# Performance work log

Hardware: AMD Instinct MI355X
Metric: run time of the kernel (lower is better)

## Reference

```python
"""One inference step (prompt group + sample group, shared weights) of a 2-layer hybrid
autoregressive decoder trunk.

Layer i uses token mixer (i mod 2): even layers = causal multi-scale pooling mixer
(PoolFormer style, 4 channel groups, trailing windows 2/4/8/16, cumulative-sum form,
mean minus self, per-group linear map, per-channel scale); odd layers = sliding-window
(128) grouped-query attention with learned per-head sinks (gpt-oss style) and rotary
positions, computed in banded 128-query blocks. Every layer is a macaron sandwich:
  x += 1/2 * SwiGLU(RMSNorm(x)); x += Mixer(RMSNorm(x)); x += 1/2 * SwiGLU(RMSNorm(x))
followed at the end of the trunk by one final RMSNorm.

Inputs
  x_prompt   (BATCH, SEQ, D_MODEL)             positions 0..SEQ-1
  x_sample   (DEC_BATCH, DEC_SEQ, D_MODEL)     positions PAST_LEN..PAST_LEN+DEC_SEQ-1
  state_pool (N_POOL_LAYERS, DEC_BATCH, 15, D_MODEL)   last 15 normalised mixer-input rows
  cache_k    (N_ATTN_LAYERS, DEC_BATCH, 128, 4, 64)    last 128 rotated keys (window buffer)
  cache_v    (N_ATTN_LAYERS, DEC_BATCH, 128, 4, 64)    last 128 values (window buffer)
  weights (see setup_inputs)
Output tuple
  y_prompt        (BATCH, SEQ, D_MODEL)
  y_sample        (DEC_BATCH, DEC_SEQ, D_MODEL)
  new_pool_prompt (N_POOL_LAYERS, BATCH, 15, D_MODEL)
  new_pool_sample (N_POOL_LAYERS, DEC_BATCH, 15, D_MODEL)
  new_k_prompt    (N_ATTN_LAYERS, BATCH, 128, 4, 64)
  new_v_prompt    (N_ATTN_LAYERS, BATCH, 128, 4, 64)
  new_k_sample    (N_ATTN_LAYERS, DEC_BATCH, 128, 4, 64)
  new_v_sample    (N_ATTN_LAYERS, DEC_BATCH, 128, 4, 64)
with N_POOL_LAYERS = ceil(DEPTH/2), N_ATTN_LAYERS = floor(DEPTH/2).
"""
import jax, jax.numpy as jnp
from jax import lax

D_MODEL = 1024
BATCH = 8
SEQ = 2048
DEPTH = 2
DEC_BATCH = 128
DEC_SEQ = 8
PAST_LEN = 8192

N_MIXERS = 2
POOL_WINDOWS = (2, 4, 8, 16)
N_POOL_GROUPS = 4
POOL_GROUP_DIM = D_MODEL // N_POOL_GROUPS
POOL_PREFIX = max(POOL_WINDOWS) - 1
N_HEADS = 16
N_KV_HEADS = 4
HEAD_DIM = 64
GROUP = N_HEADS // N_KV_HEADS
WINDOW = 128
ROPE_THETA = 10000.0
D_FF = 2816
Q_DIM = N_HEADS * HEAD_DIM
KV_DIM = N_KV_HEADS * HEAD_DIM
QKV_DIM = Q_DIM + 2 * KV_DIM
RMS_EPS = 1e-6
NEG_INF = -1e30


def rmsnorm(x, g):
    xf = x.astype(jnp.float32)
    y = xf * lax.rsqrt(jnp.mean(xf * xf, axis=-1, keepdims=True) + RMS_EPS)
    return (y * g.astype(jnp.float32)).astype(x.dtype)


def half_ffn(x, g, w_in, w_out):
    h = rmsnorm(x, g) @ w_in
    gate, up = h[..., :D_FF], h[..., D_FF:]
    return x + 0.5 * ((jax.nn.silu(gate) * up) @ w_out)


def pool_mix(u, prefix, start_pos, w, scale):
    """Causal multi-scale pooling: per group mean over trailing window minus self.
    u (B,T,D) normalised input, prefix (B,15,D) previous rows, start_pos = position of u[:,0]."""
    T = u.shape[1]
    P = POOL_PREFIX
    ext = jnp.concatenate([prefix.astype(u.dtype), u], axis=1)
    c = jnp.cumsum(ext.astype(jnp.float32), axis=1)
    c = jnp.pad(c, ((0, 0), (1, 0), (0, 0)))
    n_seen = start_pos + jnp.arange(T) + 1
    outs = []
    for gi, wg in enumerate(POOL_WINDOWS):
        sl = slice(gi * POOL_GROUP_DIM, (gi + 1) * POOL_GROUP_DIM)
        s = c[:, P + 1:P + T + 1, sl] - c[:, P + 1 - wg:P + T + 1 - wg, sl]
        cnt = jnp.minimum(n_seen, wg).astype(jnp.float32)[:, None]
        p = s / cnt - u[..., sl].astype(jnp.float32)
        outs.append(jnp.einsum("btc,cd->btd", p, w[gi].astype(jnp.float32)))
    y = jnp.concatenate(outs, axis=-1) * scale.astype(jnp.float32)
    return y.astype(u.dtype), ext[:, -P:]


def rope(x, pos):
    half = HEAD_DIM // 2
    inv = ROPE_THETA ** (-jnp.arange(half, dtype=jnp.float32) / half)
    ang = pos.astype(jnp.float32)[:, None] * inv[None, :]
    cos = jnp.cos(ang)[:, None, :]
    sin = jnp.sin(ang)[:, None, :]
    xf = x.astype(jnp.float32)
    x1, x2 = xf[..., :half], xf[..., half:]
    return jnp.concatenate([x1 * cos - x2 * sin, x2 * cos + x1 * sin], axis=-1).astype(x.dtype)


def project_qkv(u, pos, w_qkv, b_qkv):
    h = u @ w_qkv + b_qkv
    lead = u.shape[:-1]
    q = h[..., :Q_DIM].reshape(*lead, N_HEADS, HEAD_DIM)
    k = h[..., Q_DIM:Q_DIM + KV_DIM].reshape(*lead, N_KV_HEADS, HEAD_DIM)
    v = h[..., Q_DIM + KV_DIM:].reshape(*lead, N_KV_HEADS, HEAD_DIM)
    return rope(q, pos), rope(k, pos), v


def band_mask(qpos, kpos):
    d = qpos[..., :, None] - kpos[..., None, :]
    return (d >= 0) & (d < WINDOW) & (kpos[..., None, :] >= 0)


def attend_with_sinks(q, k, v, mask, sinks):
    s = jnp.einsum("...qhgd,...khd->...hgqk", q, k).astype(jnp.float32) * (HEAD_DIM ** -0.5)
    s = jnp.where(mask, s, NEG_INF)
    sink = sinks.astype(jnp.float32).reshape(N_KV_HEADS, GROUP, 1, 1)
    m = jnp.maximum(jnp.max(s, axis=-1, keepdims=True), sink)
    e = jnp.exp(s - m)
    p = e / (jnp.sum(e, axis=-1, keepdims=True) + jnp.exp(sink - m))
    return jnp.einsum("...hgqk,...khd->...qhgd", p.astype(v.dtype), v)


def swa_prompt(u, w_qkv, b_qkv, w_o, b_o, sinks):
    B, T, _ = u.shape
    nb = T // WINDOW
    pos = jnp.arange(T)
    q, k, v = project_qkv(u, pos, w_qkv, b_qkv)
    qb = q.reshape(B, nb, WINDOW, N_KV_HEADS, GROUP, HEAD_DIM)
    pad = jnp.zeros((B, WINDOW, N_KV_HEADS, HEAD_DIM), k.dtype)
    kb = jnp.concatenate([pad, k], axis=1).reshape(B, nb + 1, WINDOW, N_KV_HEADS, HEAD_DIM)
    vb = jnp.concatenate([pad, v], axis=1).reshape(B, nb + 1, WINDOW, N_KV_HEADS, HEAD_DIM)
    kband = jnp.concatenate([kb[:, :-1], kb[:, 1:]], axis=2)
    vband = jnp.concatenate([vb[:, :-1], vb[:, 1:]], axis=2)
    qpos = pos.reshape(nb, WINDOW)
    kpos = jnp.arange(nb)[:, None] * WINDOW - WINDOW + jnp.arange(2 * WINDOW)[None, :]
    mask = band_mask(qpos, kpos)[None, :, None, None]
    o = attend_with_sinks(qb, kband, vband, mask, sinks).reshape(B, T, Q_DIM)
    return o @ w_o + b_o, k[:, -WINDOW:], v[:, -WINDOW:]


def swa_sample(u, k_buf, v_buf, w_qkv, b_qkv, w_o, b_o, sinks):
    B, T, _ = u.shape
    pos = PAST_LEN + jnp.arange(T)
    q, k, v = project_qkv(u, pos, w_qkv, b_qkv)
    kk = jnp.concatenate([k_buf.astype(k.dtype), k], axis=1)
    vv = jnp.concatenate([v_buf.astype(v.dtype), v], axis=1)
    kpos = PAST_LEN - WINDOW + jnp.arange(WINDOW + T)
    mask = band_mask(pos, kpos)[None, None, None]
    qg = q.reshape(B, T, N_KV_HEADS, GROUP, HEAD_DIM)
    o = attend_with_sinks(qg, kk, vv, mask, sinks).reshape(B, T, Q_DIM)
    return o @ w_o + b_o, kk[:, -WINDOW:], vv[:, -WINDOW:]


def setup_inputs(seed: int = 0) -> dict:
    key = jax.random.key(seed)
    ks = jax.random.split(key, 24)
    f32 = jnp.float32
    n_pool = (DEPTH + 1) // 2
    n_attn = DEPTH // 2
    nrm = lambda k, s: jax.random.normal(k, s, f32)
    return {
        "x_prompt": nrm(ks[0], (BATCH, SEQ, D_MODEL)),
        "x_sample": nrm(ks[1], (DEC_BATCH, DEC_SEQ, D_MODEL)),
        "state_pool": nrm(ks[2], (n_pool, DEC_BATCH, POOL_PREFIX, D_MODEL)),
        "cache_k": nrm(ks[3], (n_attn, DEC_BATCH, WINDOW, N_KV_HEADS, HEAD_DIM)),
        "cache_v": nrm(ks[4], (n_attn, DEC_BATCH, WINDOW, N_KV_HEADS, HEAD_DIM)),
        "norm_ffn1": 1.0 + 0.05 * nrm(ks[5], (DEPTH, D_MODEL)),
        "ffn1_w_in": nrm(ks[6], (DEPTH, D_MODEL, 2 * D_FF)) * D_MODEL ** -0.5,
        "ffn1_w_out": nrm(ks[7], (DEPTH, D_FF, D_MODEL)) * D_FF ** -0.5,
        "norm_mix": 1.0 + 0.05 * nrm(ks[8], (DEPTH, D_MODEL)),
        "norm_ffn2": 1.0 + 0.05 * nrm(ks[9], (DEPTH, D_MODEL)),
        "ffn2_w_in": nrm(ks[10], (DEPTH, D_MODEL, 2 * D_FF)) * D_MODEL ** -0.5,
        "ffn2_w_out": nrm(ks[11], (DEPTH, D_FF, D_MODEL)) * D_FF ** -0.5,
        "pool_w": nrm(ks[12], (n_pool, N_POOL_GROUPS, POOL_GROUP_DIM, POOL_GROUP_DIM)) * POOL_GROUP_DIM ** -0.5,
        "pool_scale": 1.0 + 0.05 * nrm(ks[13], (n_pool, D_MODEL)),
        "attn_w_qkv": nrm(ks[14], (n_attn, D_MODEL, QKV_DIM)) * D_MODEL ** -0.5,
        "attn_b_qkv": 0.02 * nrm(ks[15], (n_attn, QKV_DIM)),
        "attn_w_o": nrm(ks[16], (n_attn, Q_DIM, D_MODEL)) * Q_DIM ** -0.5,
        "attn_b_o": 0.02 * nrm(ks[17], (n_attn, D_MODEL)),
        "attn_sinks": nrm(ks[18], (n_attn, N_HEADS)),
        "norm_final": 1.0 + 0.05 * nrm(ks[19], (D_MODEL,)),
    }


def reference(x_prompt, x_sample, state_pool, cache_k, cache_v,
              norm_ffn1, ffn1_w_in, ffn1_w_out, norm_mix, norm_ffn2, ffn2_w_in, ffn2_w_out,
              pool_w, pool_scale, attn_w_qkv, attn_b_qkv, attn_w_o, attn_b_o, attn_sinks,
              norm_final):
    xp, xs = x_prompt, x_sample
    pool_p, pool_s, kp_l, vp_l, ks_l, vs_l = [], [], [], [], [], []
    for i in range(DEPTH):
        xp = half_ffn(xp, norm_ffn1[i], ffn1_w_in[i], ffn1_w_out[i])
        xs = half_ffn(xs, norm_ffn1[i], ffn1_w_in[i], ffn1_w_out[i])
        up = rmsnorm(xp, norm_mix[i])
        us = rmsnorm(xs, norm_mix[i])
        j = i // N_MIXERS
        if i % N_MIXERS == 0:
            zeros = jnp.zeros((up.shape[0], POOL_PREFIX, D_MODEL), up.dtype)
            yp, sp = pool_mix(up, zeros, 0, pool_w[j], pool_scale[j])
            ys, ss = pool_mix(us, state_pool[j], PAST_LEN, pool_w[j], pool_scale[j])
            pool_p.append(sp)
            pool_s.append(ss)
        else:
            yp, kp, vp = swa_prompt(up, attn_w_qkv[j], attn_b_qkv[j], attn_w_o[j], attn_b_o[j], attn_sinks[j])
            ys, kn, vn = swa_sample(us, cache_k[j], cache_v[j], attn_w_qkv[j], attn_b_qkv[j],
                                    attn_w_o[j], attn_b_o[j], attn_sinks[j])
            kp_l.append(kp)
            vp_l.append(vp)
            ks_l.append(kn)
            vs_l.append(vn)
        xp = xp + yp
        xs = xs + ys
        xp = half_ffn(xp, norm_ffn2[i], ffn2_w_in[i], ffn2_w_out[i])
        xs = half_ffn(xs, norm_ffn2[i], ffn2_w_in[i], ffn2_w_out[i])
    y_prompt = rmsnorm(xp, norm_final)
    y_sample = rmsnorm(xs, norm_final)
    new_pool_prompt = jnp.stack(pool_p)
    new_pool_sample = jnp.stack(pool_s)
    new_k_prompt = jnp.stack(kp_l)
    new_v_prompt = jnp.stack(vp_l)
    new_k_sample = jnp.stack(ks_l)
    new_v_sample = jnp.stack(vs_l)
    return (y_prompt, y_sample, new_pool_prompt, new_pool_sample,
            new_k_prompt, new_v_prompt, new_k_sample, new_v_sample)
```

## Files before the change

### kernel.hip

```cpp
#include <hip/hip_runtime.h>
#include <cstdio>
#include <cstdint>

#ifndef PHMASK
#define PHMASK 127
#endif
#ifndef MK_ONE_LAUNCH
#define MK_ONE_LAUNCH 1
#endif

constexpr int DM = 1024, DFF = 2816, NPB = 8, TPS = 2048, MP = NPB * TPS, NSB = 128, TSS = 8, MS = NSB * TSS, MT = MP + MS;
constexpr int QKVN = 1536, NHEAD = 16, NKV = 4, HD = 64, KVD = 256;
constexpr int PAST = 8192;
constexpr float RMS_EPS = 1e-6f;
constexpr float LOG2E = 1.4426950408889634f;
constexpr float QSCALE = 0.125f * LOG2E;
constexpr size_t O_Y = 0;
constexpr size_t O_POOLP = (size_t)MT * DM;
constexpr size_t O_POOLS = O_POOLP + (size_t)NPB * 15 * DM;
constexpr size_t O_KP = O_POOLS + (size_t)NSB * 15 * DM;
constexpr size_t O_VP = O_KP + (size_t)NPB * 128 * KVD;
constexpr size_t O_KS = O_VP + (size_t)NPB * 128 * KVD;
constexpr size_t O_VS = O_KS + (size_t)NSB * 128 * KVD;
constexpr size_t O_END = O_VS + (size_t)NSB * 128 * KVD;

namespace pg8 {
#define PG8_LAS __attribute__((address_space(3)))
typedef unsigned short bf16_t;
typedef short bf16x8 __attribute__((ext_vector_type(8)));
typedef float f32x4 __attribute__((ext_vector_type(4)));
typedef float f32x2 __attribute__((ext_vector_type(2)));
typedef unsigned u32x4 __attribute__((ext_vector_type(4)));
typedef unsigned u32x2 __attribute__((ext_vector_type(2)));
constexpr int BM = 256, BK = 64, HALF = 128, HTB = HALF * BK * 2, STAGE_BYTES = 8 * HTB, NXCD = 8, WGM = 8;

__host__ __device__ __forceinline__ int lds_byte(int r, int c) { const int st = (r >> 4) * 2 + (c >> 5), rr = r & 15, cc = c & 31, ob = rr * 64 + cc * 2; return st * 1024 + (ob ^ (((ob >> 9) & 1) << 5)); }
__host__ __device__ __forceinline__ void stage_rc(int b, int& R, int& C) { const int st = b / 1024, sb = b % 1024, swz = sb ^ (((sb >> 9) & 1) << 5); R = (st >> 1) * 16 + swz / 64; C = (st & 1) * 32 + (swz % 64) / 2; }
__host__ __device__ __forceinline__ int perm32(int rho) { const int n = rho >> 4, i = rho & 15; return 8 * (i >> 2) + 4 * n + (i & 3); }

struct Unit { int pm, pn; };
struct Gemm { const bf16_t* A; const bf16_t* Bt; int M, N, K, lda, ldb, a_pn_cols; };

struct StaticOrder {
    int nM, nN, nwg, G, c;
    __host__ __device__ void init(int M, int N, int G_, int c_) { nM = M / BM; nN = N / BM; nwg = nM * nN; G = G_; c = c_; }
    __host__ __device__ bool next(int i, Unit& u) const {
        const long L = (long)i * G + c; if (L >= nwg) return false;
        int wgid = (int)L; { const int q = nwg / NXCD, r = nwg % NXCD, xcd = wgid % NXCD, off = wgid / NXCD; wgid = (xcd < r ? xcd * (q + 1) : r * (q + 1) + (xcd - r) * q) + off; }
        const int nig = WGM * nN, gid = wgid / nig, fm = gid * WGM, gsz = (nM - fm) < WGM ? (nM - fm) : WGM;
        u.pm = fm + ((wgid % nig) % gsz); u.pn = (wgid % nig) / gsz; return true;
    }
    __device__ __forceinline__ void a_ready(const Unit&) const {}
    __device__ __forceinline__ void done(const Unit&) const {}
};

__device__ __forceinline__ unsigned cvt_pk_bf16(float lo, float hi) { unsigned r; asm volatile("v_cvt_pk_bf16_f32 %0, %1, %2" : "=v"(r) : "v"(lo), "v"(hi)); return r; }

__device__ __forceinline__ float row_rstd(const float* ssq, int row) {
    const f32x4* p = (const f32x4*)(ssq + (size_t)row * 16);
    const f32x4 a = p[0], b = p[1], c = p[2], d = p[3];
    const float s = (((a[0] + a[1]) + (a[2] + a[3])) + ((b[0] + b[1]) + (b[2] + b[3]))) + (((c[0] + c[1]) + (c[2] + c[3])) + ((d[0] + d[1]) + (d[2] + d[3])));
    return 1.0f / sqrtf(s * (1.0f / DM) + RMS_EPS);
}

struct EpiSwiglu {
    static constexpr bool PERM = true, AFTER_DRAIN = false;
    bf16_t* H; const float* ssq;
    __device__ __forceinline__ void operator()(const f32x4 (&acc)[2][2][4][2], const Unit& u, int wr, int wc, int fr, int fq) const {
        const int row0 = u.pm * BM + wr * 64 + fr, col0 = u.pn * HALF + wc * 32 + 8 * fq;
#pragma unroll
        for (int ai = 0; ai < 2; ++ai)
#pragma unroll
            for (int m = 0; m < 4; ++m) {
                const int row = row0 + ai * HALF + m * 16;
                const float rs = row_rstd(ssq, row);
                unsigned w[4];
#pragma unroll
                for (int n = 0; n < 2; ++n) {
                    float o[4];
#pragma unroll
                    for (int i = 0; i < 4; ++i) { const float g = acc[ai][0][m][n][i] * rs, up = acc[ai][1][m][n][i] * rs;
                        const float e = __builtin_amdgcn_exp2f(-g * LOG2E); o[i] = g * __builtin_amdgcn_rcpf(1.0f + e) * up; }
                    w[2 * n] = cvt_pk_bf16(o[0], o[1]); w[2 * n + 1] = cvt_pk_bf16(o[2], o[3]);
                }
                *(u32x4*)(H + (size_t)row * DFF + col0) = (u32x4){w[0], w[1], w[2], w[3]};
                if (m & 1) asm volatile("" ::: "memory");
            }
    }
};
struct EpiRes {
    static constexpr bool PERM = false, AFTER_DRAIN = false;
    const float* xold_lo; const float* xold_hi; float* xnew; bf16_t* xb; float* ssq; const float* bias;
    __device__ __forceinline__ void operator()(const f32x4 (&acc)[2][2][4][2], const Unit& u, int wr, int wc, int fr, int fq) const {
        const int row0 = u.pm * BM + wr * 64 + fr, col0 = u.pn * BM + wc * 32 + 4 * fq;
        f32x4 bv[2][2];
#pragma unroll
        for (int bj = 0; bj < 2; ++bj)
#pragma unroll
            for (int n = 0; n < 2; ++n) bv[bj][n] = bias ? *(const f32x4*)(bias + col0 + bj * HALF + n * 16) : (f32x4){0.f, 0.f, 0.f, 0.f};
#pragma unroll
        for (int ai = 0; ai < 2; ++ai)
#pragma unroll
            for (int m = 0; m < 4; ++m) {
                const int row = row0 + ai * HALF + m * 16;
                const float* xo = (row < MP) ? xold_lo + (size_t)row * DM + col0 : xold_hi + (size_t)(row - MP) * DM + col0;
                float* xn = xnew + (size_t)row * DM + col0; bf16_t* xbp = xb + (size_t)row * DM + col0;
                float s = 0.f;
#pragma unroll
                for (int bj = 0; bj < 2; ++bj)
#pragma unroll
                    for (int n = 0; n < 2; ++n) {
                        const f32x4 v = *(const f32x4*)(xo + bj * HALF + n * 16) + acc[ai][bj][m][n] + bv[bj][n];
                        *(f32x4*)(xn + bj * HALF + n * 16) = v;
                        *(u32x2*)(xbp + bj * HALF + n * 16) = (u32x2){cvt_pk_bf16(v[0], v[1]), cvt_pk_bf16(v[2], v[3])};
                        s += (v[0] * v[0] + v[1] * v[1]) + (v[2] * v[2] + v[3] * v[3]);
                    }
                s += __shfl_xor(s, 16); s += __shfl_xor(s, 32);
                if (fq == 0) ssq[(size_t)row * 16 + u.pn * 4 + wc] = s;
                asm volatile("" ::: "memory");
            }
    }
};
struct EpiQKV {
    static constexpr bool PERM = true, AFTER_DRAIN = false;
    bf16_t* Q; bf16_t* K; bf16_t* V; const float* ssq; const float* bias; const float* rope; float* out;
    __device__ __forceinline__ void operator()(const f32x4 (&acc)[2][2][4][2], const Unit& u, int wr, int wc, int fr, int fq) const {
        const int row0 = u.pm * BM + wr * 64 + fr, pn = u.pn, dd0 = 8 * fq, nat0 = pn * 256 + wc * 64 + dd0;
        f32x4 bv[2][2];
#pragma unroll
        for (int bj = 0; bj < 2; ++bj)
#pragma unroll
            for (int n = 0; n < 2; ++n) bv[bj][n] = *(const f32x4*)(bias + nat0 + bj * 32 + 4 * n);
#pragma unroll
        for (int ai = 0; ai < 2; ++ai)
#pragma unroll
            for (int m = 0; m < 4; ++m) {
                const int row = row0 + ai * HALF + m * 16;
                const float rs = row_rstd(ssq, row);
                f32x4 v[2][2];
#pragma unroll
                for (int bj = 0; bj < 2; ++bj)
#pragma unroll
                    for (int n = 0; n < 2; ++n) v[bj][n] = acc[ai][bj][m][n] * rs + bv[bj][n];
                if (pn < 5) {
                    const int pidx = (row < MP) ? (row & (TPS - 1)) : TPS + ((row - MP) & (TSS - 1));
                    const f32x4* rp = (const f32x4*)(rope + ((size_t)pidx * 32 + dd0) * 2);
#pragma unroll
                    for (int n = 0; n < 2; ++n) {
                        const f32x4 cs0 = rp[2 * n], cs1 = rp[2 * n + 1];
                        const float c[4] = {cs0[0], cs0[2], cs1[0], cs1[2]}, s[4] = {cs0[1], cs0[3], cs1[1], cs1[3]};
                        const f32x4 x1 = v[0][n], x2 = v[1][n];
#pragma unroll
                        for (int i = 0; i < 4; ++i) { v[0][n][i] = x1[i] * c[i] - x2[i] * s[i]; v[1][n][i] = x2[i] * c[i] + x1[i] * s[i]; }
                    }
                }
                if (pn < 4) {
#pragma unroll
                    for (int bj = 0; bj < 2; ++bj) { const f32x4 a = v[bj][0] * QSCALE, b = v[bj][1] * QSCALE;
                        *(u32x4*)(Q + (size_t)row * DM + nat0 + bj * 32) = (u32x4){cvt_pk_bf16(a[0], a[1]), cvt_pk_bf16(a[2], a[3]), cvt_pk_bf16(b[0], b[1]), cvt_pk_bf16(b[2], b[3])}; }
                } else {
                    bf16_t* kv = (pn == 4) ? K : V;
                    const int c0 = wc * 64 + dd0;
#pragma unroll
                    for (int bj = 0; bj < 2; ++bj) { const f32x4 a = v[bj][0], b = v[bj][1];
                        *(u32x4*)(kv + (size_t)row * KVD + c0 + bj * 32) = (u32x4){cvt_pk_bf16(a[0], a[1]), cvt_pk_bf16(a[2], a[3]), cvt_pk_bf16(b[0], b[1]), cvt_pk_bf16(b[2], b[3])}; }
                    float* dst = nullptr;
                    if (row < MP) { const int t = row & (TPS - 1); if (t >= TPS - 128) dst = out + ((pn == 4) ? O_KP : O_VP) + ((size_t)(row >> 11) * 128 + (t - (TPS - 128))) * KVD + c0; }
                    else { const int r = row - MP; dst = out + ((pn == 4) ? O_KS : O_VS) + ((size_t)(r >> 3) * 128 + 120 + (r & 7)) * KVD + c0; }
                    if (dst) {
#pragma unroll
                        for (int bj = 0; bj < 2; ++bj)
#pragma unroll
                            for (int n = 0; n < 2; ++n) *(f32x4*)(dst + bj * 32 + 4 * n) = v[bj][n];
                    }
                }
                asm volatile("" ::: "memory");
            }
    }
};

template <class Epi, class Sched, bool ALIGN_EPI = false, bool SP2 = false>
__device__ __forceinline__ void gemm_phase(PG8_LAS unsigned char* lds, const Gemm g, const Sched& S, const Epi& E, const int tid) {
    const int wid = __builtin_amdgcn_readfirstlane(tid >> 6), lane = tid & 63, wr = wid >> 2, wc = wid & 3, fr = lane & 15, fq = lane >> 4;
    const int K = g.K, nt = K / BK;
    unsigned voffA[2], voffB[2];
#pragma unroll
    for (int i = 0; i < 2; ++i) { int R, C; stage_rc(tid * 16 + i * 8192, R, C); const int Rb = Epi::PERM ? ((R & ~31) + perm32(R & 31)) : R;
        voffA[i] = (unsigned)(R * g.lda + C) * 2u; voffB[i] = (unsigned)(Rb * g.ldb + C) * 2u; }
    const size_t kstep = (size_t)(BK * 2);
    const size_t hstepA = (size_t)HALF * g.lda * 2, hstepB = (size_t)HALF * g.ldb * 2;
    const size_t tstepA = 2 * hstepA, tstepB = 2 * hstepB;
    const size_t pnA = (size_t)g.a_pn_cols * 2;
    const unsigned ldsw = (unsigned)wid * 1024u;
    const int aoff = lds_byte(wr * 64 + fr, fq * 8), boff = lds_byte(wc * 32 + fr, fq * 8);
#define PG8_SA(b, h) (((b) * 2 + (h)) * HTB)
#define PG8_SB(b, h) ((4 + (b) * 2 + (h)) * HTB)
#define PG8_STAGE(bufoff, gbase, voff) do { _Pragma("unroll") for (int _i = 0; _i < 2; ++_i) \
        __builtin_amdgcn_global_load_lds((const unsigned*)((const char*)(gbase) + (voff)[_i]), (PG8_LAS unsigned*)(lds + (bufoff) + ldsw + _i * 8192), 16, 0, 0); } while (0)
#define PG8_LDA(dst, b, h) do { _Pragma("unroll") for (int m = 0; m < 4; ++m) _Pragma("unroll") for (int k = 0; k < 2; ++k) dst[m][k] = *(const PG8_LAS bf16x8*)(lds + PG8_SA(b, h) + aoff + m * 2048 + k * 1024); } while (0)
#define PG8_LDB(dst, b, h) do { _Pragma("unroll") for (int n = 0; n < 2; ++n) _Pragma("unroll") for (int k = 0; k < 2; ++k) dst[n][k] = *(const PG8_LAS bf16x8*)(lds + PG8_SB(b, h) + boff + n * 2048 + k * 1024); } while (0)
#define PG8_MMA(ai, bj, At, Bt) do { __builtin_amdgcn_s_setprio(1); _Pragma("unroll") for (int m = 0; m < 4; ++m) _Pragma("unroll") for (int n = 0; n < 2; ++n) _Pragma("unroll") for (int k = 0; k < 2; ++k) \
        acc[ai][bj][m][n] = __builtin_amdgcn_mfma_f32_16x16x32_bf16(Bt[n][k], At[m][k], acc[ai][bj][m][n], 0, 0, 0); __builtin_amdgcn_s_setprio(0); } while (0)
#define PG8_WAIT_V(n) asm volatile("s_waitcnt vmcnt(" #n ")" ::: "memory")
#define PG8_WAIT_L(n) asm volatile("s_waitcnt lgkmcnt(" #n ")" ::: "memory")
#define PG8_BAR __builtin_amdgcn_s_barrier()
#define PG8_SCHED __builtin_amdgcn_sched_barrier(0)
    Unit cur, nxt; int ui = 0;
    if (!S.next(0, cur)) return;
    f32x4 acc[2][2][4][2];
#pragma unroll
    for (int a = 0; a < 2; ++a)
#pragma unroll
        for (int b = 0; b < 2; ++b)
#pragma unroll
            for (int m = 0; m < 4; ++m)
#pragma unroll
                for (int n = 0; n < 2; ++n) acc[a][b][m][n] = (f32x4){0.f, 0.f, 0.f, 0.f};
    bf16x8 At[4][2], B0[2][2], B1[2][2];
    const char* cA = (const char*)g.A + (size_t)cur.pm * tstepA + (size_t)cur.pn * pnA; const char* cB = (const char*)g.Bt + (size_t)cur.pn * tstepB;
    S.a_ready(cur);
    if constexpr (SP2) {
        PG8_STAGE(PG8_SB(0, 0), cB, voffB); PG8_STAGE(PG8_SB(0, 1), cB + hstepB, voffB); PG8_STAGE(PG8_SA(0, 0), cA, voffA); PG8_STAGE(PG8_SA(0, 1), cA + hstepA, voffA);
        if (wr == 1) PG8_BAR;
        PG8_WAIT_V(2); PG8_BAR;
        PG8_STAGE(PG8_SB(1, 0), cB + kstep, voffB); PG8_STAGE(PG8_SA(1, 0), cA + kstep, voffA); PG8_STAGE(PG8_SB(1, 1), cB + hstepB + kstep, voffB);
        PG8_WAIT_V(6); PG8_BAR;
    } else {
        PG8_STAGE(PG8_SB(0, 0), cB, voffB); PG8_STAGE(PG8_SA(0, 0), cA, voffA); PG8_STAGE(PG8_SB(0, 1), cB + hstepB, voffB); PG8_STAGE(PG8_SA(0, 1), cA + hstepA, voffA);
        if (wr == 1) PG8_BAR;
        PG8_WAIT_V(4); PG8_BAR;
        PG8_STAGE(PG8_SB(1, 0), cB + kstep, voffB); PG8_STAGE(PG8_SA(1, 0), cA + kstep, voffA); PG8_STAGE(PG8_SB(1, 1), cB + hstepB + kstep, voffB);
        PG8_WAIT_V(6); PG8_BAR;
    }
    for (;;) {
        const bool has_next = S.next(ui + 1, nxt);
        const char* nA = has_next ? (const char*)g.A + (size_t)nxt.pm * tstepA + (size_t)nxt.pn * pnA : cA; const char* nB = has_next ? (const char*)g.Bt + (size_t)nxt.pn * tstepB : cB;
        for (int t = 0; t < nt; t += 2) {
            const bool last = (t == nt - 2);
            const char* a1 = cA + (size_t)(t + 1) * kstep;
            const char* a2 = last ? nA : cA + (size_t)(t + 2) * kstep; const char* b2 = last ? nB : cB + (size_t)(t + 2) * kstep;
            const char* a3 = a2 + kstep; const char* b3 = b2 + kstep;
            if (last && has_next) S.a_ready(nxt);
            if constexpr (SP2) {
            PG8_LDB(B0, 0, 0); PG8_LDB(B1, 0, 1); PG8_SCHED; PG8_LDA(At, 0, 0); PG8_STAGE(PG8_SA(1, 1), a1 + hstepA, voffA);
            PG8_WAIT_V(8); PG8_WAIT_L(0); PG8_BAR; PG8_MMA(0, 0, At, B0); PG8_MMA(0, 1, At, B1); PG8_BAR; PG8_SCHED;
            PG8_LDA(At, 0, 1); PG8_STAGE(PG8_SB(0, 0), b2, voffB); PG8_STAGE(PG8_SB(0, 1), b2 + hstepB, voffB); PG8_STAGE(PG8_SA(0, 0), a2, voffA);
            PG8_WAIT_V(8); PG8_WAIT_L(0); PG8_BAR; PG8_MMA(1, 0, At, B0); PG8_MMA(1, 1, At, B1); PG8_BAR; PG8_SCHED;
            PG8_LDB(B0, 1, 0); PG8_LDB(B1, 1, 1); PG8_SCHED; PG8_LDA(At, 1, 0); PG8_STAGE(PG8_SA(0, 1), a2 + hstepA, voffA);
            PG8_WAIT_V(8); PG8_WAIT_L(0); PG8_BAR; PG8_MMA(0, 0, At, B0); PG8_MMA(0, 1, At, B1); PG8_BAR; PG8_SCHED;
            PG8_LDA(At, 1, 1); PG8_STAGE(PG8_SB(1, 0), b3, voffB); PG8_STAGE(PG8_SB(1, 1), b3 + hstepB, voffB); PG8_STAGE(PG8_SA(1, 0), a3, voffA);
            PG8_WAIT_V(8); PG8_WAIT_L(0); PG8_BAR; PG8_MMA(1, 0, At, B0); PG8_MMA(1, 1, At, B1); PG8_BAR; PG8_SCHED;
            } else {
            PG8_LDB(B0, 0, 0); PG8_SCHED; PG8_LDA(At, 0, 0); PG8_STAGE(PG8_SA(1, 1), a1 + hstepA, voffA);
            PG8_WAIT_L(8); PG8_BAR; PG8_WAIT_L(0); PG8_MMA(0, 0, At, B0); PG8_BAR; PG8_SCHED;
            PG8_LDB(B1, 0, 1); PG8_STAGE(PG8_SB(0, 0), b2, voffB);
            PG8_BAR; PG8_WAIT_L(0); PG8_MMA(0, 1, At, B1); PG8_BAR;
            PG8_LDA(At, 0, 1); PG8_STAGE(PG8_SA(0, 0), a2, voffA);
            PG8_BAR; PG8_WAIT_L(0); PG8_MMA(1, 0, At, B0); PG8_BAR; PG8_SCHED;
            PG8_STAGE(PG8_SB(0, 1), b2 + hstepB, voffB);
            PG8_WAIT_V(6); PG8_BAR; PG8_MMA(1, 1, At, B1); PG8_BAR;
            PG8_LDB(B0, 1, 0); PG8_SCHED; PG8_LDA(At, 1, 0); PG8_STAGE(PG8_SA(0, 1), a2 + hstepA, voffA);
            PG8_WAIT_L(8); PG8_BAR; PG8_WAIT_L(0); PG8_MMA(0, 0, At, B0); PG8_BAR; PG8_SCHED;
            PG8_LDB(B1, 1, 1); PG8_STAGE(PG8_SB(1, 0), b3, voffB);
            PG8_BAR; PG8_WAIT_L(0); PG8_MMA(0, 1, At, B1); PG8_BAR;
            PG8_LDA(At, 1, 1); PG8_STAGE(PG8_SA(1, 0), a3, voffA);
            PG8_BAR; PG8_WAIT_L(0); PG8_MMA(1, 0, At, B0); PG8_BAR; PG8_SCHED;
            PG8_STAGE(PG8_SB(1, 1), b3 + hstepB, voffB);
            PG8_WAIT_V(6); PG8_BAR; PG8_MMA(1, 1, At, B1); PG8_BAR;
            }
        }
        if constexpr (ALIGN_EPI) { if (wr == 0) PG8_BAR; }
        if constexpr (!Epi::AFTER_DRAIN) { int le = lane; asm volatile("" : "+v"(le)); E(acc, cur, wr, wc, le & 15, le >> 4); S.done(cur); }
        if (!has_next) break;
#pragma unroll
        for (int a = 0; a < 2; ++a)
#pragma unroll
            for (int b = 0; b < 2; ++b)
#pragma unroll
                for (int m = 0; m < 4; ++m)
#pragma unroll
                    for (int n = 0; n < 2; ++n) acc[a][b][m][n] = (f32x4){0.f, 0.f, 0.f, 0.f};
        cur = nxt; cA = nA; cB = nB; ++ui;
        if constexpr (ALIGN_EPI) { if (wr == 1) PG8_BAR; }
    }
    PG8_WAIT_V(0);
    if constexpr (!ALIGN_EPI) { if (wr == 0) PG8_BAR; }
    PG8_BAR;
#undef PG8_SA
#undef PG8_SB
#undef PG8_STAGE
#undef PG8_LDA
#undef PG8_LDB
#undef PG8_MMA
#undef PG8_WAIT_V
#undef PG8_WAIT_L
#undef PG8_BAR
#undef PG8_SCHED
}
}

#define GAS __attribute__((address_space(1)))
#define LAS __attribute__((address_space(3)))
typedef unsigned short bf16;
typedef unsigned v4u __attribute__((ext_vector_type(4)));
typedef unsigned v2u __attribute__((ext_vector_type(2)));
typedef float f32x4 __attribute__((ext_vector_type(4)));
typedef float f32x2 __attribute__((ext_vector_type(2)));
typedef float f32x16 __attribute__((ext_vector_type(16)));
typedef short bf16x8 __attribute__((ext_vector_type(8)));
typedef short s16x4 __attribute__((ext_vector_type(4)));
typedef GAS unsigned gu32;
#define RLX_AGENT __ATOMIC_RELAXED, __HIP_MEMORY_SCOPE_AGENT
#define LDS_WAIT() asm volatile("s_waitcnt lgkmcnt(0)" ::: "memory")
#define VM_WAIT() asm volatile("s_waitcnt vmcnt(0)" ::: "memory")
__device__ __forceinline__ unsigned f2bf(float f) { unsigned u = __builtin_bit_cast(unsigned, f); return (u + 0x7fffu + ((u >> 16) & 1u)) >> 16; }
__device__ __forceinline__ unsigned pk2(float lo, float hi) { return f2bf(lo) | (f2bf(hi) << 16); }
__device__ __forceinline__ float bf2f(unsigned short b) { return __builtin_bit_cast(float, (unsigned)b << 16); }

constexpr int NWAVES = 8;
constexpr size_t MiB = 1u << 20;
constexpr size_t WS_CTL = 0, CTL_ZERO_BYTES = 64 * 1024;
constexpr size_t WS_ROPE = 1 * MiB;
constexpr size_t WS_SSQ = 2 * MiB;
constexpr size_t WS_WQKV = 4 * MiB, WS_WO = 7 * MiB, WS_WPOOL = 9 * MiB;
constexpr size_t WS_W1 = 10 * MiB, W1_BYTES = (size_t)2 * DFF * DM * 2;
constexpr size_t WS_W2 = 54 * MiB, W2_BYTES = (size_t)DM * DFF * 2;
constexpr size_t WS_XB = 76 * MiB;
constexpr size_t WS_H = 110 * MiB;
constexpr size_t WS_P = WS_H, WS_Q = WS_H, WS_O = WS_H + 34 * MiB, WS_K = WS_H + 68 * MiB, WS_V = WS_H + 77 * MiB;
constexpr size_t WS_END = 204 * MiB;
static_assert(WS_W1 + 4 * W1_BYTES <= WS_W2 && WS_W2 + 4 * W2_BYTES <= WS_XB && WS_XB + (size_t)MT * DM * 2 <= WS_H && WS_H + (size_t)MT * DFF * 2 <= WS_END, "ws map");
static_assert(WS_V + (size_t)MT * KVD * 2 <= WS_END && WS_K + (size_t)MT * KVD * 2 <= WS_V && WS_O + (size_t)MT * DM * 2 <= WS_K, "ws map 2");
constexpr int CW_BAR = 4096;
constexpr int RING_OFF = 0, RING_BYTES = 131072;
constexpr int LDSCTL_OFF = RING_BYTES, MISC_OFF = LDSCTL_OFF + 320;
constexpr int LDS_BYTES = 147456;

#define XB_TMO      128
#define XB_XCNT(j)  (256  + 64 * (j))
#define XB_XSUB(j)  (1280 + 64 * (j))
#define XB_XGEN(j)  (2304 + 64 * (j))
#define XB_TOP      3328
#define XB_TOPGEN   3392
#define XCD_BAR_WORDS 3456
#define XB_SPIN_CAP (1u << 18)
__device__ __forceinline__ unsigned xb_ld(unsigned* p)              { return __hip_atomic_load(p, __ATOMIC_RELAXED, __HIP_MEMORY_SCOPE_AGENT); }
__device__ __forceinline__ unsigned xb_add(unsigned* p, unsigned v) { return __hip_atomic_fetch_add(p, v, __ATOMIC_RELAXED, __HIP_MEMORY_SCOPE_AGENT); }
__device__ __forceinline__ unsigned xb_xcc_id() { return (unsigned)__builtin_amdgcn_s_getreg((3 << 11) | 20) & 0xFu; }
#define XB_SPIN(cond, bar) do { unsigned _sp = 0; while (cond) { __builtin_amdgcn_s_sleep(1); \
    if ((++_sp & 255u) == 0u) { if (xb_ld(&(bar)[XB_TMO])) break; if (_sp > XB_SPIN_CAP) { atomicAdd(&(bar)[XB_TMO], 1u); break; } } } } while (0)
struct XcdBarrier { unsigned* bar; unsigned x; volatile LAS unsigned* st; };
__device__ __forceinline__ XcdBarrier xcd_barrier_post(unsigned* bar, volatile LAS unsigned* st) {
    XcdBarrier b; b.bar = bar; b.x = xb_xcc_id(); b.st = st;
    if (threadIdx.x == 0) (void)xb_add(&bar[XB_XCNT(b.x)], 1u);
    return b;
}
__device__ __forceinline__ void xcd_barrier_complete(unsigned* bar, unsigned x, unsigned& nloc, unsigned& nx) {
    const unsigned G = gridDim.x * gridDim.y * gridDim.z;
    unsigned sum, cnt, mine, sp = 0u;
    for (;;) {
        sum = 0u; cnt = 0u; mine = 0u;
#pragma unroll
        for (unsigned j = 0; j < 16; ++j) { const unsigned c = xb_ld(&bar[XB_XCNT(j)]); sum += c; cnt += (c > 0u) ? 1u : 0u; mine = (j == x) ? c : mine; }
        if (sum == G) break;
        __builtin_amdgcn_s_sleep(1);
        if ((++sp & 255u) == 0u) { if (xb_ld(&bar[XB_TMO])) break; if (sp > XB_SPIN_CAP) { atomicAdd(&bar[XB_TMO], 1u); break; } }
    }
    nloc = mine > 0u ? mine : 1u; nx = cnt > 0u ? cnt : 1u;
}
__device__ __forceinline__ void xcd_barrier(const XcdBarrier& b) {
    asm volatile("s_waitcnt vmcnt(0)" ::: "memory");
    __syncthreads();
    if (threadIdx.x == 0) {
        unsigned* bar = b.bar;
        __builtin_amdgcn_s_waitcnt(0);
        unsigned nloc = b.st[0], nx = b.st[1];
        if (nloc == 0u) { xcd_barrier_complete(bar, b.x, nloc, nx); b.st[0] = nloc; b.st[1] = nx; }
        const unsigned old = xb_add(&bar[XB_XSUB(b.x)], 1u);
        const unsigned gen = old / nloc;
        if (old + 1u == (gen + 1u) * nloc) {
            __builtin_amdgcn_fence(__ATOMIC_RELEASE, "agent");
            asm volatile("s_waitcnt vmcnt(0)" ::: "memory");
            const unsigned og = xb_add(&bar[XB_TOP], 1u);
            const unsigned tg = og / nx;
            if (og + 1u == (tg + 1u) * nx) xb_add(&bar[XB_TOPGEN], 1u);
            else XB_SPIN(xb_ld(&bar[XB_TOPGEN]) == tg, bar);
            __builtin_amdgcn_fence(__ATOMIC_ACQUIRE, "agent");
            xb_add(&bar[XB_XGEN(b.x)], 1u);
            asm volatile("s_waitcnt vmcnt(0)" ::: "memory");
        } else {
            XB_SPIN(xb_ld(&bar[XB_XGEN(b.x)]) == gen, bar);
            __builtin_amdgcn_fence(__ATOMIC_ACQUIRE, "agent");
            asm volatile("s_waitcnt vmcnt(0)" ::: "memory");
        }
    }
    __syncthreads();
}

struct Frame {
    LAS unsigned char* lds;
    int tid, lane, wave, vcu, G;
};
__device__ __forceinline__ float wave_sum(float v) {
#pragma unroll
    for (int o = 1; o < 64; o <<= 1) v += __shfl_xor(v, o);
    return v;
}

__device__ __forceinline__ void transpose_item(const float* W, int ldw, bf16* WT, int K, int drow0, int scol0, int k0, const float* kscale, const float* nscale, float cscale, LAS float* scr, int lane) {
    const float ns = nscale ? nscale[drow0 + (lane & 31)] * cscale : cscale;
#pragma unroll 8
    for (int i = 0; i < 32; ++i) { const int kk = 2 * i + (lane >> 5); float w = W[(size_t)(k0 + kk) * ldw + scol0 + (lane & 31)] * ns; if (kscale) w *= kscale[k0 + kk]; scr[kk * 33 + (lane & 31)] = w; }
    LDS_WAIT(); asm volatile("" ::: "memory");
    const int c = lane & 7;
#pragma unroll
    for (int j = 0; j < 4; ++j) { const int n = (lane >> 3) + 8 * j; const LAS float* s = scr + (8 * c) * 33 + n;
        v4u o; o.x = pk2(s[0 * 33], s[1 * 33]); o.y = pk2(s[2 * 33], s[3 * 33]); o.z = pk2(s[4 * 33], s[5 * 33]); o.w = pk2(s[6 * 33], s[7 * 33]);
        *(GAS v4u*)(WT + (size_t)(drow0 + n) * K + k0 + 8 * c) = o; }
    LDS_WAIT(); asm volatile("" ::: "memory");
}
struct Ptrs {
    const float *xp, *xs, *spool, *ck, *cv, *n1, *w1in, *w1out, *nmix, *n2, *w2in, *w2out, *poolw, *pscale, *wqkv, *bqkv, *wo, *bo, *sinks, *nfin;
    float* out; unsigned char* ws;
};
__device__ __forceinline__ void p0_prologue(const Frame& F, const Ptrs& P) {
    LAS float* scr = (LAS float*)(F.lds + RING_OFF + F.wave * 16384);
    const int gw = F.vcu * NWAVES + F.wave, NGW = F.G * NWAVES;
    constexpr int I_W1 = (DM / 64) * (2 * DFF / 32), I_W2 = (DFF / 64) * (DM / 32), I_FFN = I_W1 + I_W2;
    constexpr int I_QKV = (DM / 64) * (QKVN / 32), I_WO = (DM / 64) * (DM / 32), I_POOL = 4 * 4 * 8;
    constexpr int NITEMS = 4 * I_FFN + I_QKV + I_WO + I_POOL;
    for (int it = gw; it < NITEMS; it += NGW) {
        int r = it;
        if (r < 4 * I_FFN) {
            const int f = r / I_FFN; r -= f * I_FFN; const int layer = f >> 1, second = f & 1;
            const float* win = (second ? P.w2in : P.w1in) + (size_t)layer * DM * 2 * DFF;
            const float* wout = (second ? P.w2out : P.w1out) + (size_t)layer * DFF * DM;
            const float* gn = (second ? P.n2 : P.n1) + layer * DM;
            if (r < I_W1) { const int nblk = 2 * DFF / 32, kb = r / nblk, nb = r % nblk, j = 32 * nb;
                const int scol = ((j >> 7) & 1) * DFF + (j >> 8) * 128 + (j & 127);
                transpose_item(win, 2 * DFF, (bf16*)(P.ws + WS_W1 + f * W1_BYTES), DM, j, scol, 64 * kb, gn, nullptr, 1.0f, scr, F.lane);
            } else { r -= I_W1; const int nblk = DM / 32, kb = r / nblk, nb = r % nblk;
                transpose_item(wout, DM, (bf16*)(P.ws + WS_W2 + f * W2_BYTES), DFF, 32 * nb, 32 * nb, 64 * kb, nullptr, nullptr, 0.5f, scr, F.lane); }
            continue;
        }
        r -= 4 * I_FFN;
        if (r < I_QKV) { const int nblk = QKVN / 32, kb = r / nblk, nb = r % nblk, j = 32 * nb;
            const int scol = (j >> 8) * 256 + ((j >> 5) & 3) * 64 + ((j >> 7) & 1) * 32;
            transpose_item(P.wqkv, QKVN, (bf16*)(P.ws + WS_WQKV), DM, j, scol, 64 * kb, P.nmix + DM, nullptr, 1.0f, scr, F.lane); continue; }
        r -= I_QKV;
        if (r < I_WO) { const int nblk = DM / 32, kb = r / nblk, nb = r % nblk;
            transpose_item(P.wo, DM, (bf16*)(P.ws + WS_WO), DM, 32 * nb, 32 * nb, 64 * kb, nullptr, nullptr, 1.0f, scr, F.lane); continue; }
        r -= I_WO;
        { const int gi = r >> 5, kb = (r >> 3) & 3, nb = r & 7;
            transpose_item(P.poolw + (size_t)gi * 65536, 256, (bf16*)(P.ws + WS_WPOOL), 256, gi * 256 + 32 * nb, 32 * nb, 64 * kb, nullptr, P.pscale, 1.0f, scr, F.lane); }
    }
    {
        float* rope = (float*)(P.ws + WS_ROPE);
        const double r1 = 1.0 / sqrt(sqrt(sqrt(10.0)));
        for (int e = (F.vcu * NWAVES * 64) + F.tid; e < (TPS + TSS) * 32; e += F.G * NWAVES * 64) {
            const int pidx = e >> 5, d = e & 31; const int pos = pidx < TPS ? pidx : PAST + (pidx - TPS);
            double inv = 1.0; for (int i = 0; i < d; ++i) inv *= r1;
            double turns = (double)pos * inv * 0.15915494309189535; turns -= floor(turns);
            const float a = (float)(turns * 6.283185307179586);
            rope[2 * e] = cosf(a); rope[2 * e + 1] = sinf(a);
        }
    }
    {
        bf16* XB = (bf16*)(P.ws + WS_XB); float* SSQ = (float*)(P.ws + WS_SSQ);
        for (int m = gw; m < MT; m += NGW) {
            const float* xrow = (m < MP) ? P.xp + (size_t)m * DM : P.xs + (size_t)(m - MP) * DM;
            const GAS f32x4* xr = (const GAS f32x4*)xrow + F.lane;
            f32x4 v[4]; float s = 0.f;
#pragma unroll
            for (int j = 0; j < 4; ++j) { v[j] = xr[64 * j]; s += (v[j][0] * v[j][0] + v[j][1] * v[j][1]) + (v[j][2] * v[j][2] + v[j][3] * v[j][3]); }
            s = wave_sum(s);
            GAS unsigned long long* o8 = (GAS unsigned long long*)(XB + (size_t)m * DM) + F.lane;
#pragma unroll
            for (int j = 0; j < 4; ++j) o8[64 * j] = (unsigned long long)pk2(v[j][0], v[j][1]) | ((unsigned long long)pk2(v[j][2], v[j][3]) << 32);
            if (F.lane < 16) SSQ[(size_t)m * 16 + F.lane] = (F.lane == 0) ? s : 0.f;
        }
    }
}

template <int WG, int NROWS>
__device__ __forceinline__ void pool_rows(const float* X, int r0, int tpos0, const float* hist_raw  , bool hist_x, const LAS float* rs  ,
                                          f32x2 g, int c0, bf16* Pm, float* np_out  , int np_t0) {
    f32x2 h[16];
#pragma unroll
    for (int k = 0; k < 16; ++k) h[k] = (f32x2){0.f, 0.f};
    if (hist_x) {
#pragma unroll
        for (int k = 1; k < 16; ++k) { const f32x2 x = *(const f32x2*)(X + (size_t)(r0 - 16 + k) * DM + c0); h[k] = x * rs[k - 1] * g; }
    } else if (hist_raw) {
#pragma unroll
        for (int k = 1; k < 16; ++k) h[k] = *(const f32x2*)(hist_raw + (size_t)(k - 1) * DM + c0);
    }
    for (int blk = 0; blk < (NROWS + 15) / 16; ++blk) {
#pragma unroll
        for (int k = 0; k < 16; ++k) {
            if (blk * 16 + k < NROWS) {
                const int lr = blk * 16 + k, row = r0 + lr, tpos = tpos0 + lr;
                const f32x2 x = *(const f32x2*)(X + (size_t)row * DM + c0);
                const f32x2 u = x * rs[15 + lr] * g;
                h[k] = u;
                f32x2 s = u;
#pragma unroll
                for (int j = 1; j < WG; ++j) s += h[(k - j) & 15];
                const int cnt = (tpos + 1 < WG) ? tpos + 1 : WG;
                const f32x2 p = s * (1.0f / (float)cnt) - u;
                *(unsigned*)(Pm + (size_t)row * DM + c0) = pk2(p[0], p[1]);
                if (tpos >= np_t0) *(f32x2*)(np_out + (size_t)(tpos - np_t0) * DM + c0) = u;
            }
        }
    }
}
template <int NROWS>
__device__ __forceinline__ void pool_unit(const Frame& F, const Ptrs& P, int r0, int tpos0, const float* hist_raw, bool hist_x, float* np_out, int np_t0) {
    const float* X = P.out + O_Y; const float* SSQ = (const float*)(P.ws + WS_SSQ); bf16* Pm = (bf16*)(P.ws + WS_P);
    LAS float* rs = (LAS float*)(F.lds + RING_OFF);
    __syncthreads();
    if (F.tid < 15 + NROWS) { const int row = r0 - 15 + F.tid; rs[F.tid] = (F.tid >= 15 || hist_x) ? pg8::row_rstd(SSQ, row) : 0.f; }
    __syncthreads();
    const int c0 = 2 * F.tid; const f32x2 g = *(const f32x2*)(P.nmix + c0);
    const int gi = F.tid >> 7;
    if (gi == 0) pool_rows<2, NROWS>(X, r0, tpos0, hist_raw, hist_x, rs, g, c0, Pm, np_out, np_t0);
    else if (gi == 1) pool_rows<4, NROWS>(X, r0, tpos0, hist_raw, hist_x, rs, g, c0, Pm, np_out, np_t0);
    else if (gi == 2) pool_rows<8, NROWS>(X, r0, tpos0, hist_raw, hist_x, rs, g, c0, Pm, np_out, np_t0);
    else pool_rows<16, NROWS>(X, r0, tpos0, hist_raw, hist_x, rs, g, c0, Pm, np_out, np_t0);
}
__device__ __forceinline__ void pool_phase(const Frame& F, const Ptrs& P) {
    for (int u = F.vcu; u < MP / 64; u += F.G) {
        const int r0 = u * 64, b = r0 >> 11, t0 = r0 & (TPS - 1);
        pool_unit<64>(F, P, r0, t0, nullptr, t0 > 0, P.out + O_POOLP + (size_t)b * 15 * DM, TPS - 15);
    }
    for (int b = F.vcu; b < NSB; b += F.G) {
        const float* sp = P.spool + (size_t)b * 15 * DM; float* np = P.out + O_POOLS + (size_t)b * 15 * DM;
        for (int e = F.tid; e < 7 * DM / 4; e += NWAVES * 64) ((f32x4*)np)[e] = ((const f32x4*)(sp + 8 * DM))[e];
        pool_unit<8>(F, P, MP + b * TSS, PAST, sp, false, np, PAST - 7);
    }
}

namespace att {
constexpr int LDS_K = 0, LDS_V = 3 * 8192, LDS_WS = 6 * 8192, LDS_OST = LDS_WS + NWAVES * 256, LDS_TOTAL = LDS_OST + NWAVES * 4096;
__device__ __forceinline__ int crow(int r, int hi) { return (r & 3) + 8 * (r >> 2) + 4 * hi; }
__device__ __forceinline__ unsigned cvtpk_s(float lo, float hi) { typedef float f2 __attribute__((ext_vector_type(2))); typedef __bf16 b2 __attribute__((ext_vector_type(2))); f2 v = {lo, hi}; b2 b = __builtin_convertvector(v, b2); return __builtin_bit_cast(unsigned, b); }
typedef short v4i16_t __attribute__((ext_vector_type(4)));
__device__ __forceinline__ s16x4 vtr(const LAS unsigned char* p) { return __builtin_bit_cast(s16x4, __builtin_amdgcn_ds_read_tr16_b64_v4i16((LAS v4i16_t*)p)); }
constexpr float NEG = -1.0e30f;

struct Soft { v4u pa[5][2]; float l; };
__device__ __forceinline__ void softmax5(f32x16 (&sc)[5], float sk, Soft& R) {
    float m = sk;
#pragma unroll
    for (int i = 0; i < 5; ++i)
#pragma unroll
        for (int r = 0; r < 16; ++r) m = fmaxf(m, sc[i][r]);
    { auto rr = __builtin_amdgcn_permlane32_swap(__float_as_uint(m), __float_as_uint(m), false, false); m = fmaxf(__uint_as_float(rr[0]), __uint_as_float(rr[1])); }
    float l = 0.f;
#pragma unroll
    for (int i = 0; i < 5; ++i) {
#pragma unroll
        for (int r = 0; r < 16; ++r) { const float p = __builtin_amdgcn_exp2f(sc[i][r] - m); sc[i][r] = p; l += p; }
#pragma unroll
        for (int s = 0; s < 2; ++s) R.pa[i][s] = (v4u){cvtpk_s(sc[i][8 * s + 0], sc[i][8 * s + 1]), cvtpk_s(sc[i][8 * s + 2], sc[i][8 * s + 3]), cvtpk_s(sc[i][8 * s + 4], sc[i][8 * s + 5]), cvtpk_s(sc[i][8 * s + 6], sc[i][8 * s + 7])};
    }
    { auto rr = __builtin_amdgcn_permlane32_swap(__float_as_uint(l), __float_as_uint(l), false, false); l = __uint_as_float(rr[0]) + __uint_as_float(rr[1]); }
    R.l = l + __builtin_amdgcn_exp2f(sk - m);
}

__device__ __forceinline__ void prompt_unit(const Frame& F, int b, int kvh, int qb, const bf16* Q, const bf16* K, const bf16* V, bf16* O, const float* sinks) {
    const int lane = F.lane, wid = F.wave, r32 = lane & 31, hi = lane >> 5;
    LAS unsigned char* lds = F.lds + RING_OFF;
    const int q0 = qb * 64, jmin = (qb >= 2) ? 0 : 2 - qb;
    const long rowbase = (long)b * TPS;
    __syncthreads();
#pragma unroll
    for (int j = 0; j < 3; ++j) if (j >= jmin) {
        const long kr0 = rowbase + q0 - 128 + 64 * j;
        const v4u kv = *(const v4u*)(K + (kr0 + lane) * KVD + kvh * 64 + wid * 8);
        *(LAS v4u*)(lds + LDS_K + j * 8192 + wid * 1024 + lane * 16) = kv;
        const v4u vv = *(const v4u*)(V + (kr0 + 16 * (wid & 3) + (lane >> 2)) * KVD + kvh * 64 + (wid >> 2) * 32 + (lane & 3) * 8);
        *(LAS v4u*)(lds + LDS_V + j * 8192 + wid * 1024 + lane * 16) = vv;
    }
    const int g = wid >> 1, half = wid & 1, h = 4 * kvh + g;
    const bf16* Qw = Q + (rowbase + q0 + 32 * half) * DM + h * HD;
    bf16x8 qr[4];
#pragma unroll
    for (int d0 = 0; d0 < 4; ++d0) qr[d0] = *(const bf16x8*)(Qw + (long)r32 * DM + d0 * 16 + hi * 8);
    const float sk = sinks[h] * LOG2E;
    __syncthreads();
    f32x16 sc[5];
#pragma unroll
    for (int i = 0; i < 5; ++i) {
        const int kb = half + i, tile = kb >> 1, p = kb & 1;
        if (tile >= jmin) {
            const LAS unsigned char* kp = lds + LDS_K + tile * 8192 + p * 512 + hi * 1024 + r32 * 16;
            f32x16 a = {};
#pragma unroll
            for (int d0 = 0; d0 < 4; ++d0) a = __builtin_amdgcn_mfma_f32_32x32x16_bf16(*(const LAS bf16x8*)(kp + d0 * 2048), qr[d0], a, 0, 0, 0);
            sc[i] = a;
        } else {
#pragma unroll
            for (int r = 0; r < 16; ++r) sc[i][r] = NEG;
        }
    }
#pragma unroll
    for (int r = 0; r < 16; ++r) { const int kk = crow(r, hi); if (!(kk > r32)) sc[0][r] = NEG; if (!(kk <= r32)) sc[4][r] = NEG; }
    Soft S; softmax5(sc, sk, S);
    f32x16 o[2]; o[0] = f32x16{}; o[1] = f32x16{};
#pragma unroll
    for (int i = 0; i < 5; ++i) {
        const int kb = half + i, tile = kb >> 1, p = kb & 1;
        if (tile >= jmin) {
            const LAS unsigned char* vp = lds + LDS_V + tile * 8192 + ((lane >> 4) & 1) * 32 + (lane & 3) * 8 + (4 * hi + ((lane & 15) >> 2)) * 64;
#pragma unroll
            for (int s = 0; s < 2; ++s)
#pragma unroll
                for (int d0 = 0; d0 < 2; ++d0) {
                    const s16x4 lo = vtr(vp + d0 * 4096 + (2 * p + s) * 1024), hh = vtr(vp + d0 * 4096 + (2 * p + s) * 1024 + 512);
                    const bf16x8 vf = (bf16x8){lo[0], lo[1], lo[2], lo[3], hh[0], hh[1], hh[2], hh[3]};
                    o[d0] = __builtin_amdgcn_mfma_f32_32x32x16_bf16(__builtin_bit_cast(bf16x8, S.pa[i][s]), vf, o[d0], 0, 0, 0);
                }
        }
    }
    LAS float* wsf = (LAS float*)(lds + LDS_WS) + wid * 64;
    if (hi == 0) wsf[r32] = S.l;
    LDS_WAIT();
    LAS bf16* stg = (LAS bf16*)(lds + LDS_OST) + wid * 2048;
#pragma unroll
    for (int r = 0; r < 16; ++r) { const int orow = crow(r, hi); const float rl = __builtin_amdgcn_rcpf(wsf[orow]);
#pragma unroll
        for (int d0 = 0; d0 < 2; ++d0) stg[orow * 64 + d0 * 32 + r32] = (bf16)f2bf(o[d0][r] * rl); }
    LDS_WAIT();
    bf16* Ow = O + (rowbase + q0 + 32 * half) * DM + h * HD;
#pragma unroll
    for (int i = 0; i < 4; ++i) { const int row = i * 8 + (lane >> 3), ch = lane & 7; const v4u v = *(const LAS v4u*)(stg + row * 64 + ch * 8); *(v4u*)(Ow + (long)row * DM + ch * 8) = v; }
}

__device__ __forceinline__ void sample_unit(int lane, int b, int kvh, const bf16* Q, const bf16* Kn, const bf16* Vn, const float* ck, const float* cv, bf16* O, const float* sinks, LAS float* wsf) {
    const int r32 = lane & 31, hi = lane >> 5, qi = r32 & 7, h = 4 * kvh + (r32 >> 3);
    const long qrow = (long)MP + b * TSS + qi;
    bf16x8 qr[4];
#pragma unroll
    for (int d0 = 0; d0 < 4; ++d0) qr[d0] = *(const bf16x8*)(Q + qrow * DM + h * HD + d0 * 16 + hi * 8);
    const float sk = sinks[h] * LOG2E;
    f32x16 sc[5];
#pragma unroll
    for (int blk = 0; blk < 4; ++blk) {
        f32x16 a = {};
        const float* kp = ck + ((size_t)(b * 128 + 32 * blk + r32) * NKV + kvh) * HD + hi * 8;
#pragma unroll
        for (int d0 = 0; d0 < 4; ++d0) { const f32x4 x0 = *(const f32x4*)(kp + d0 * 16), x1 = *(const f32x4*)(kp + d0 * 16 + 4);
            const v4u kw = (v4u){cvtpk_s(x0[0], x0[1]), cvtpk_s(x0[2], x0[3]), cvtpk_s(x1[0], x1[1]), cvtpk_s(x1[2], x1[3])};
            a = __builtin_amdgcn_mfma_f32_32x32x16_bf16(__builtin_bit_cast(bf16x8, kw), qr[d0], a, 0, 0, 0); }
        sc[blk] = a;
    }
    {
        f32x16 a = {};
        const bf16* kp = Kn + ((long)MP + b * TSS + (r32 & 7)) * KVD + kvh * HD + hi * 8;
#pragma unroll
        for (int d0 = 0; d0 < 4; ++d0) { v4u kw = *(const v4u*)(kp + d0 * 16); if (r32 >= 8) kw = (v4u){0u, 0u, 0u, 0u};
            a = __builtin_amdgcn_mfma_f32_32x32x16_bf16(__builtin_bit_cast(bf16x8, kw), qr[d0], a, 0, 0, 0); }
        sc[4] = a;
    }
#pragma unroll
    for (int blk = 0; blk < 5; ++blk)
#pragma unroll
        for (int r = 0; r < 16; ++r) { const int j = 32 * blk + crow(r, hi); if (!(j >= qi + 1 && j <= 128 + qi)) sc[blk][r] = NEG; }
    Soft S; softmax5(sc, sk, S);
    f32x16 o[2]; o[0] = f32x16{}; o[1] = f32x16{};
#pragma unroll
    for (int blk = 0; blk < 4; ++blk)
#pragma unroll
        for (int s = 0; s < 2; ++s)
#pragma unroll
            for (int d0 = 0; d0 < 2; ++d0) {
                float vv[8];
#pragma unroll
                for (int jj = 0; jj < 8; ++jj) { const int key = 32 * blk + 16 * s + 8 * (jj >> 2) + 4 * hi + (jj & 3); vv[jj] = cv[((size_t)(b * 128 + key) * NKV + kvh) * HD + d0 * 32 + r32]; }
                const v4u vw = (v4u){cvtpk_s(vv[0], vv[1]), cvtpk_s(vv[2], vv[3]), cvtpk_s(vv[4], vv[5]), cvtpk_s(vv[6], vv[7])};
                o[d0] = __builtin_amdgcn_mfma_f32_32x32x16_bf16(__builtin_bit_cast(bf16x8, S.pa[blk][s]), __builtin_bit_cast(bf16x8, vw), o[d0], 0, 0, 0);
            }
#pragma unroll
    for (int d0 = 0; d0 < 2; ++d0) {
        unsigned short e[4];
#pragma unroll
        for (int jj = 0; jj < 4; ++jj) e[jj] = Vn[((long)MP + b * TSS + 4 * hi + jj) * KVD + kvh * HD + d0 * 32 + r32];
        const v4u vw = (v4u){(unsigned)e[0] | ((unsigned)e[1] << 16), (unsigned)e[2] | ((unsigned)e[3] << 16), 0u, 0u};
        o[d0] = __builtin_amdgcn_mfma_f32_32x32x16_bf16(__builtin_bit_cast(bf16x8, S.pa[4][0]), __builtin_bit_cast(bf16x8, vw), o[d0], 0, 0, 0);
    }
    if (hi == 0) wsf[r32] = S.l;
    LDS_WAIT();
#pragma unroll
    for (int r = 0; r < 16; ++r) { const int q = crow(r, hi); const float rl = __builtin_amdgcn_rcpf(wsf[q]);
        bf16* orow = O + ((long)MP + b * TSS + (q & 7)) * DM + (4 * kvh + (q >> 3)) * HD + r32;
#pragma unroll
        for (int d0 = 0; d0 < 2; ++d0) orow[d0 * 32] = (bf16)f2bf(o[d0][r] * rl); }
    LDS_WAIT();
}

__device__ __forceinline__ void attn_phase(const Frame& F, const Ptrs& P) {
    const bf16* Q = (const bf16*)(P.ws + WS_Q); const bf16* K = (const bf16*)(P.ws + WS_K); const bf16* V = (const bf16*)(P.ws + WS_V); bf16* O = (bf16*)(P.ws + WS_O);
    constexpr int NPU = NPB * NKV * 32;
    const int per = (NPU + F.G - 1) / F.G;
    for (int i = 0; i < per; ++i) { const int u = F.vcu * per + i; if (u < NPU) prompt_unit(F, u >> 7, (u >> 5) & 3, u & 31, Q, K, V, O, P.sinks); }
    __syncthreads();
    LAS float* wsf = (LAS float*)(F.lds + RING_OFF + LDS_WS) + F.wave * 64;
    const int gw = F.vcu * NWAVES + F.wave, NGW = F.G * NWAVES;
    for (int u = gw; u < NSB * NKV; u += NGW) sample_unit(F.lane, u >> 2, u & 3, Q, K, V, P.ck, P.cv, O, P.sinks, wsf);
    {
        constexpr int PER_B = 120 * KVD / 4;
        const int gt = F.vcu * NWAVES * 64 + F.tid, NT = F.G * NWAVES * 64;
        for (int e = gt; e < 2 * NSB * PER_B; e += NT) {
            const int which = e / (NSB * PER_B), r = e - which * (NSB * PER_B), b = r / PER_B, w = r - b * PER_B;
            const f32x4* src = (const f32x4*)(which ? P.cv : P.ck) + (size_t)b * (128 * KVD / 4) + (8 * KVD / 4) + w;
            f32x4* dst = (f32x4*)(P.out + (which ? O_VS : O_KS)) + (size_t)b * (128 * KVD / 4) + w;
            *dst = *src;
        }
    }
}
}

__device__ __forceinline__ void final_phase(const Frame& F, const Ptrs& P) {
    float* X = P.out + O_Y; const float* SSQ = (const float*)(P.ws + WS_SSQ);
    const int gw = F.vcu * NWAVES + F.wave, NGW = F.G * NWAVES;
    f32x4 gv[4];
#pragma unroll
    for (int j = 0; j < 4; ++j) gv[j] = ((const f32x4*)P.nfin)[64 * j + F.lane];
    for (int m = gw; m < MT; m += NGW) {
        const float rs = pg8::row_rstd(SSQ, m);
        f32x4* xr = (f32x4*)(X + (size_t)m * DM) + F.lane;
#pragma unroll
        for (int j = 0; j < 4; ++j) xr[64 * j] = xr[64 * j] * rs * gv[j];
    }
}

constexpr int NPHASES = 15;
struct Args { const float* in[20]; float* out; unsigned char* ws; int ph_lo, ph_hi; };
__global__ void __launch_bounds__(NWAVES * 64, 2) mk_fwd(Args args) {
    extern __shared__ __attribute__((aligned(16))) unsigned char lds_raw[];
    {
        LAS unsigned char* l0 = (LAS unsigned char*)lds_raw;
        for (int u = threadIdx.x; u < (LDS_BYTES - LDSCTL_OFF) / 4; u += NWAVES * 64) ((LAS unsigned*)(l0 + LDSCTL_OFF))[u] = 0u;
        __syncthreads();
    }
    const int lo = args.ph_lo, hi = args.ph_hi;
    XcdBarrier bar; bar.bar = (unsigned*)(args.ws + WS_CTL) + CW_BAR; bar.x = 0; bar.st = nullptr;
    if (hi - lo > 1) bar = xcd_barrier_post((unsigned*)(args.ws + WS_CTL) + CW_BAR, (volatile LAS unsigned*)((LAS unsigned char*)lds_raw + MISC_OFF) + 8);
    for (int ph = lo; ph < hi; ++ph) {
        int tid = threadIdx.x; asm volatile("" : "+v"(tid));
        int bx = blockIdx.x, G = gridDim.x; asm volatile("" : "+s"(bx), "+s"(G));
        const __attribute__((address_space(4))) Args* ap = (const __attribute__((address_space(4))) Args*)__builtin_amdgcn_kernarg_segment_ptr(); asm volatile("" : "+s"(ap));
        Frame F;
        F.lds = (LAS unsigned char*)lds_raw;
        F.tid = tid; F.lane = tid & 63; F.wave = __builtin_amdgcn_readfirstlane(tid >> 6);
        F.G = G; F.vcu = (G % 8 == 0) ? (bx % 8) * (G / 8) + bx / 8 : bx;
        Ptrs P;
        P.xp = ap->in[0]; P.xs = ap->in[1]; P.spool = ap->in[2]; P.ck = ap->in[3]; P.cv = ap->in[4]; P.n1 = ap->in[5]; P.w1in = ap->in[6]; P.w1out = ap->in[7];
        P.nmix = ap->in[8]; P.n2 = ap->in[9]; P.w2in = ap->in[10]; P.w2out = ap->in[11]; P.poolw = ap->in[12]; P.pscale = ap->in[13]; P.wqkv = ap->in[14]; P.bqkv = ap->in[15];
        P.wo = ap->in[16]; P.bo = ap->in[17]; P.sinks = ap->in[18]; P.nfin = ap->in[19]; P.out = ap->out; P.ws = ap->ws;
        unsigned char* ws = P.ws;
        bf16* XB = (bf16*)(ws + WS_XB); bf16* Hb = (bf16*)(ws + WS_H); float* SSQ = (float*)(ws + WS_SSQ);
        float* X = P.out + O_Y;
        if (ph == 0 && (PHMASK & 1)) {
            p0_prologue(F, P);
        } else if ((ph == 1 || ph == 5 || ph == 7 || ph == 12) && (PHMASK & 2)) {
            const int f = (ph == 1) ? 0 : (ph == 5) ? 1 : (ph == 7) ? 2 : 3;
            pg8::Gemm g{XB, (const bf16*)(ws + WS_W1 + f * W1_BYTES), MT, 2 * DFF, DM, DM, DM, 0};
            pg8::StaticOrder S; S.init(MT, 2 * DFF, F.G, bx);
            pg8::EpiSwiglu E{Hb, SSQ};
            pg8::gemm_phase<pg8::EpiSwiglu, pg8::StaticOrder, true, true>(F.lds + RING_OFF, g, S, E, F.tid);
        } else if ((ph == 2 || ph == 6 || ph == 8 || ph == 13 || ph == 4 || ph == 11) && (PHMASK & 4)) {
            pg8::Gemm g; pg8::EpiRes E;
            E.xold_lo = X; E.xold_hi = X + (size_t)MP * DM; E.xnew = X; E.xb = XB; E.ssq = SSQ; E.bias = nullptr;
            if (ph == 4) { g = pg8::Gemm{(const bf16*)(ws + WS_P), (const bf16*)(ws + WS_WPOOL), MT, DM, 256, DM, 256, 256}; }
            else if (ph == 11) { g = pg8::Gemm{(const bf16*)(ws + WS_O), (const bf16*)(ws + WS_WO), MT, DM, DM, DM, DM, 0}; E.bias = P.bo; }
            else { const int f = (ph == 2) ? 0 : (ph == 6) ? 1 : (ph == 8) ? 2 : 3;
                g = pg8::Gemm{Hb, (const bf16*)(ws + WS_W2 + f * W2_BYTES), MT, DM, DFF, DFF, DFF, 0};
                if (ph == 2) { E.xold_lo = P.xp; E.xold_hi = P.xs; } }
            pg8::StaticOrder S; S.init(MT, DM, F.G, bx);
            pg8::gemm_phase<pg8::EpiRes, pg8::StaticOrder, true, true>(F.lds + RING_OFF, g, S, E, F.tid);
        } else if (ph == 3 && (PHMASK & 8)) {
            pool_phase(F, P);
        } else if (ph == 9 && (PHMASK & 16)) {
            pg8::Gemm g{XB, (const bf16*)(ws + WS_WQKV), MT, QKVN, DM, DM, DM, 0};
            pg8::StaticOrder S; S.init(MT, QKVN, F.G, bx);
            pg8::EpiQKV E{(bf16*)(ws + WS_Q), (bf16*)(ws + WS_K), (bf16*)(ws + WS_V), SSQ, P.bqkv, (const float*)(ws + WS_ROPE), P.out};
            pg8::gemm_phase<pg8::EpiQKV, pg8::StaticOrder, true, true>(F.lds + RING_OFF, g, S, E, F.tid);
        } else if (ph == 10 && (PHMASK & 32)) {
            att::attn_phase(F, P);
        } else if (ph == 14 && (PHMASK & 64)) {
            final_phase(F, P);
        }
        if (ph + 1 < hi) { XcdBarrier b2 = bar; unsigned* bb = bar.bar; asm volatile("" : "+s"(bb)); b2.bar = bb; xcd_barrier(b2); }
    }
}

extern "C" void kernel_launch(void* const* d_in, const int* in_sizes, int n_in, void* d_out, int out_size, void* d_ws, size_t ws_size, hipStream_t stream) {
    static int grid = 0;
    if (grid == 0) {
        if (n_in != 20 || (size_t)out_size != O_END || ws_size < WS_END) { fprintf(stderr, "kernel_launch: unexpected shapes (n_in %d out %d ws %zu)\n", n_in, out_size, ws_size); grid = -1; return; }
        int dev = 0, cus = 0, per_cu = 0;
        if (hipGetDevice(&dev) != hipSuccess || hipDeviceGetAttribute(&cus, hipDeviceAttributeMultiprocessorCount, dev) != hipSuccess) { grid = -1; return; }
        if (hipFuncSetAttribute((const void*)mk_fwd, hipFuncAttributeMaxDynamicSharedMemorySize, LDS_BYTES) != hipSuccess) { fprintf(stderr, "kernel_launch: hipFuncSetAttribute failed\n"); grid = -1; return; }
        if (hipOccupancyMaxActiveBlocksPerMultiprocessor(&per_cu, (const void*)mk_fwd, NWAVES * 64, LDS_BYTES) != hipSuccess || per_cu < 1)
            fprintf(stderr, "kernel_launch: occupancy query reports %d workgroups per CU\n", per_cu);
        (void)hipGetLastError();
        grid = cus;
    }
    if (grid < 0) return;
    (void)hipMemsetAsync((char*)d_ws + WS_CTL, 0, CTL_ZERO_BYTES, stream);
    Args a{};
    for (int i = 0; i < 20; ++i) a.in[i] = (const float*)d_in[i];
    a.out = (float*)d_out; a.ws = (unsigned char*)d_ws;
#if MK_ONE_LAUNCH
    a.ph_lo = 0; a.ph_hi = NPHASES;
    hipLaunchKernelGGL(mk_fwd, dim3(grid), dim3(NWAVES * 64), LDS_BYTES, stream, a);
#else
    for (int ph = 0; ph < NPHASES; ++ph) { a.ph_lo = ph; a.ph_hi = ph + 1; hipLaunchKernelGGL(mk_fwd, dim3(grid), dim3(NWAVES * 64), LDS_BYTES, stream, a); }
#endif
}
```

Measured before the change: 1.924 ms.

## Split-K sample-row down-projection, compact SSQ via LDS reduction, and add probe/dup phase machinery

Restructures the persistent megakernel's phase schedule. The FFN down-projection now covers only the prompt rows, and the sample rows go through a separate split-K GEMM (11 K-slices) that writes partial sums to a workspace slab, reduced later in a new fix phase. The residual epilogue now reduces per-row sum-of-squares through LDS into 4 partials instead of 16, so consumers read one f32x4, and the QKV/SwiGLU epilogues prefetch the norm and rope data ahead of use. It also adds probe knobs (DUP_MASK, PROBE_NULL_EPI) that can run phases twice or skip epilogues, and reloads kernel pointers from kernarg each phase to save registers. These changes add phases, barriers and workspace traffic in exchange for better load balance on the small sample GEMM.

```diff
diff --git a/kernel.hip b/kernel.hip
--- a/kernel.hip
+++ b/kernel.hip
@@ -3,7 +3,13 @@
 #include <cstdint>
 
 #ifndef PHMASK
-#define PHMASK 127
+#define PHMASK 255
+#endif
+#ifndef PROBE_NULL_EPI
+#define PROBE_NULL_EPI 0
+#endif
+#ifndef DUP_MASK
+#define DUP_MASK 0
 #endif
 #ifndef MK_ONE_LAUNCH
 #define MK_ONE_LAUNCH 1
@@ -33,12 +39,13 @@
 typedef unsigned u32x4 __attribute__((ext_vector_type(4)));
 typedef unsigned u32x2 __attribute__((ext_vector_type(2)));
 constexpr int BM = 256, BK = 64, HALF = 128, HTB = HALF * BK * 2, STAGE_BYTES = 8 * HTB, NXCD = 8, WGM = 8;
+constexpr int EPI_SCR_OFF = STAGE_BYTES + 4096;
 
 __host__ __device__ __forceinline__ int lds_byte(int r, int c) { const int st = (r >> 4) * 2 + (c >> 5), rr = r & 15, cc = c & 31, ob = rr * 64 + cc * 2; return st * 1024 + (ob ^ (((ob >> 9) & 1) << 5)); }
 __host__ __device__ __forceinline__ void stage_rc(int b, int& R, int& C) { const int st = b / 1024, sb = b % 1024, swz = sb ^ (((sb >> 9) & 1) << 5); R = (st >> 1) * 16 + swz / 64; C = (st & 1) * 32 + (swz % 64) / 2; }
 __host__ __device__ __forceinline__ int perm32(int rho) { const int n = rho >> 4, i = rho & 15; return 8 * (i >> 2) + 4 * n + (i & 3); }
 
-struct Unit { int pm, pn; };
+struct Unit { int pm, pn, ks; };
 struct Gemm { const bf16_t* A; const bf16_t* Bt; int M, N, K, lda, ldb, a_pn_cols; };
 
 struct StaticOrder {
@@ -48,32 +55,42 @@
         const long L = (long)i * G + c; if (L >= nwg) return false;
         int wgid = (int)L; { const int q = nwg / NXCD, r = nwg % NXCD, xcd = wgid % NXCD, off = wgid / NXCD; wgid = (xcd < r ? xcd * (q + 1) : r * (q + 1) + (xcd - r) * q) + off; }
         const int nig = WGM * nN, gid = wgid / nig, fm = gid * WGM, gsz = (nM - fm) < WGM ? (nM - fm) : WGM;
-        u.pm = fm + ((wgid % nig) % gsz); u.pn = (wgid % nig) / gsz; return true;
+        u.pm = fm + ((wgid % nig) % gsz); u.pn = (wgid % nig) / gsz; u.ks = 0; return true;
     }
     __device__ __forceinline__ void a_ready(const Unit&) const {}
     __device__ __forceinline__ void done(const Unit&) const {}
 };
 
+struct SplitOrder {
+    int c, n;
+    __device__ __forceinline__ bool next(int i, Unit& u) const { if (i > 0 || c >= n) return false; u.pm = 64 + ((c & 15) >> 2); u.pn = c & 3; u.ks = c >> 4; return true; }
+    __device__ __forceinline__ void a_ready(const Unit&) const {}
+    __device__ __forceinline__ void done(const Unit&) const {}
+};
+
 __device__ __forceinline__ unsigned cvt_pk_bf16(float lo, float hi) { unsigned r; asm volatile("v_cvt_pk_bf16_f32 %0, %1, %2" : "=v"(r) : "v"(lo), "v"(hi)); return r; }
 
-__device__ __forceinline__ float row_rstd(const float* ssq, int row) {
-    const f32x4* p = (const f32x4*)(ssq + (size_t)row * 16);
-    const f32x4 a = p[0], b = p[1], c = p[2], d = p[3];
-    const float s = (((a[0] + a[1]) + (a[2] + a[3])) + ((b[0] + b[1]) + (b[2] + b[3]))) + (((c[0] + c[1]) + (c[2] + c[3])) + ((d[0] + d[1]) + (d[2] + d[3])));
-    return 1.0f / sqrtf(s * (1.0f / DM) + RMS_EPS);
-}
+__device__ __forceinline__ float xor_shfl(float v, int lane, int mask) { return __builtin_bit_cast(float, __builtin_amdgcn_ds_bpermute((lane ^ mask) << 2, __builtin_bit_cast(int, v))); }
+__device__ __forceinline__ float rstd_of(const f32x4 a) { return 1.0f / sqrtf(((a[0] + a[1]) + (a[2] + a[3])) * (1.0f / DM) + RMS_EPS); }
+__device__ __forceinline__ float row_rstd(const float* ssq, int row) { return rstd_of(*(const f32x4*)(ssq + (size_t)row * 4)); }
 
 struct EpiSwiglu {
     static constexpr bool PERM = true, AFTER_DRAIN = false;
     bf16_t* H; const float* ssq;
-    __device__ __forceinline__ void operator()(const f32x4 (&acc)[2][2][4][2], const Unit& u, int wr, int wc, int fr, int fq) const {
+    __device__ __forceinline__ void operator()(const f32x4 (&acc)[2][2][4][2], const Unit& u, int wr, int wc, int fr, int fq, PG8_LAS unsigned char* xl, int tid) const {
+        if (H == nullptr) return;
         const int row0 = u.pm * BM + wr * 64 + fr, col0 = u.pn * HALF + wc * 32 + 8 * fq;
+        f32x4 sq[2][4];
+#pragma unroll
+        for (int ai = 0; ai < 2; ++ai)
+#pragma unroll
+            for (int m = 0; m < 4; ++m) sq[ai][m] = *(const f32x4*)(ssq + (size_t)(row0 + ai * HALF + m * 16) * 4);
 #pragma unroll
         for (int ai = 0; ai < 2; ++ai)
 #pragma unroll
             for (int m = 0; m < 4; ++m) {
                 const int row = row0 + ai * HALF + m * 16;
-                const float rs = row_rstd(ssq, row);
+                const float rs = rstd_of(sq[ai][m]);
                 unsigned w[4];
 #pragma unroll
                 for (int n = 0; n < 2; ++n) {
@@ -84,74 +101,124 @@
                     w[2 * n] = cvt_pk_bf16(o[0], o[1]); w[2 * n + 1] = cvt_pk_bf16(o[2], o[3]);
                 }
                 *(u32x4*)(H + (size_t)row * DFF + col0) = (u32x4){w[0], w[1], w[2], w[3]};
-                if (m & 1) asm volatile("" ::: "memory");
             }
     }
 };
 struct EpiRes {
     static constexpr bool PERM = false, AFTER_DRAIN = false;
-    const float* xold_lo; const float* xold_hi; float* xnew; bf16_t* xb; float* ssq; const float* bias;
-    __device__ __forceinline__ void operator()(const f32x4 (&acc)[2][2][4][2], const Unit& u, int wr, int wc, int fr, int fq) const {
+    const float* xold_lo; const float* xold_hi; float* xnew; bf16_t* xb; float* ssq; const float* bias; float accs;
+    __device__ __forceinline__ void operator()(const f32x4 (&acc)[2][2][4][2], const Unit& u, int wr, int wc, int fr, int fq, PG8_LAS unsigned char* xl, int tid) const {
+        if (xnew == nullptr) return;
         const int row0 = u.pm * BM + wr * 64 + fr, col0 = u.pn * BM + wc * 32 + 4 * fq;
+        PG8_LAS float* scr = (PG8_LAS float*)xl;
         f32x4 bv[2][2];
 #pragma unroll
         for (int bj = 0; bj < 2; ++bj)
 #pragma unroll
             for (int n = 0; n < 2; ++n) bv[bj][n] = bias ? *(const f32x4*)(bias + col0 + bj * HALF + n * 16) : (f32x4){0.f, 0.f, 0.f, 0.f};
 #pragma unroll
-        for (int ai = 0; ai < 2; ++ai)
+        for (int ai = 0; ai < 2; ++ai) {
+            f32x4 xo[4][2][2];
 #pragma unroll
             for (int m = 0; m < 4; ++m) {
                 const int row = row0 + ai * HALF + m * 16;
-                const float* xo = (row < MP) ? xold_lo + (size_t)row * DM + col0 : xold_hi + (size_t)(row - MP) * DM + col0;
+                const float* xp = (row < MP) ? xold_lo + (size_t)row * DM + col0 : xold_hi + (size_t)(row - MP) * DM + col0;
+#pragma unroll
+                for (int bj = 0; bj < 2; ++bj)
+#pragma unroll
+                    for (int n = 0; n < 2; ++n) xo[m][bj][n] = *(const f32x4*)(xp + bj * HALF + n * 16);
+            }
+#pragma unroll
+            for (int m = 0; m < 4; ++m) {
+                const int row = row0 + ai * HALF + m * 16;
                 float* xn = xnew + (size_t)row * DM + col0; bf16_t* xbp = xb + (size_t)row * DM + col0;
-                float s = 0.f;
+                float sm = 0.f;
 #pragma unroll
                 for (int bj = 0; bj < 2; ++bj)
 #pragma unroll
                     for (int n = 0; n < 2; ++n) {
-                        const f32x4 v = *(const f32x4*)(xo + bj * HALF + n * 16) + acc[ai][bj][m][n] + bv[bj][n];
+                        const f32x4 v = xo[m][bj][n] + acc[ai][bj][m][n] * accs + bv[bj][n];
                         *(f32x4*)(xn + bj * HALF + n * 16) = v;
                         *(u32x2*)(xbp + bj * HALF + n * 16) = (u32x2){cvt_pk_bf16(v[0], v[1]), cvt_pk_bf16(v[2], v[3])};
-                        s += (v[0] * v[0] + v[1] * v[1]) + (v[2] * v[2] + v[3] * v[3]);
+                        sm += (v[0] * v[0] + v[1] * v[1]) + (v[2] * v[2] + v[3] * v[3]);
                     }
-                s += __shfl_xor(s, 16); s += __shfl_xor(s, 32);
-                if (fq == 0) ssq[(size_t)row * 16 + u.pn * 4 + wc] = s;
-                asm volatile("" ::: "memory");
-            }
+                { const int ln = fr + 16 * fq; sm += xor_shfl(sm, ln, 16); sm += xor_shfl(sm, ln, 32); }
+                if (fq == 0) scr[(ai * HALF + wr * 64 + m * 16 + fr) * 4 + wc] = sm;
+            }
+            asm volatile("" ::: "memory");
+        }
+        asm volatile("s_waitcnt lgkmcnt(0)" ::: "memory"); __builtin_amdgcn_s_barrier(); asm volatile("" ::: "memory");
+        if (tid < BM) { const f32x4 p = *(const PG8_LAS f32x4*)(scr + tid * 4); ssq[(size_t)(u.pm * BM + tid) * 4 + u.pn] = (p[0] + p[1]) + (p[2] + p[3]); }
+    }
+};
+struct EpiSlab {
+    static constexpr bool PERM = false, AFTER_DRAIN = false;
+    float* slab;
+    __device__ __forceinline__ void operator()(const f32x4 (&acc)[2][2][4][2], const Unit& u, int wr, int wc, int fr, int fq, PG8_LAS unsigned char* xl, int tid) const {
+        const int unit = u.ks * 16 + (u.pm - 64) * 4 + u.pn;
+        f32x4* dst = (f32x4*)slab + (size_t)unit * 32 * 512 + tid;
+#pragma unroll
+        for (int ai = 0; ai < 2; ++ai)
+#pragma unroll
+            for (int bj = 0; bj < 2; ++bj)
+#pragma unroll
+                for (int m = 0; m < 4; ++m)
+#pragma unroll
+                    for (int n = 0; n < 2; ++n) dst[(size_t)(ai * 16 + bj * 8 + m * 2 + n) * 512] = acc[ai][bj][m][n];
     }
 };
 struct EpiQKV {
     static constexpr bool PERM = true, AFTER_DRAIN = false;
     bf16_t* Q; bf16_t* K; bf16_t* V; const float* ssq; const float* bias; const float* rope; float* out;
-    __device__ __forceinline__ void operator()(const f32x4 (&acc)[2][2][4][2], const Unit& u, int wr, int wc, int fr, int fq) const {
+    __device__ __forceinline__ void operator()(const f32x4 (&acc)[2][2][4][2], const Unit& u, int wr, int wc, int fr, int fq, PG8_LAS unsigned char* xl, int tid) const {
         const int row0 = u.pm * BM + wr * 64 + fr, pn = u.pn, dd0 = 8 * fq, nat0 = pn * 256 + wc * 64 + dd0;
         f32x4 bv[2][2];
 #pragma unroll
         for (int bj = 0; bj < 2; ++bj)
 #pragma unroll
             for (int n = 0; n < 2; ++n) bv[bj][n] = *(const f32x4*)(bias + nat0 + bj * 32 + 4 * n);
-#pragma unroll
-        for (int ai = 0; ai < 2; ++ai)
-#pragma unroll
-            for (int m = 0; m < 4; ++m) {
+        float rs8[2][4];
+        {
+            f32x4 sq[2][4];
+#pragma unroll
+            for (int ai = 0; ai < 2; ++ai)
+#pragma unroll
+                for (int m = 0; m < 4; ++m) sq[ai][m] = *(const f32x4*)(ssq + (size_t)(row0 + ai * HALF + m * 16) * 4);
+#pragma unroll
+            for (int ai = 0; ai < 2; ++ai)
+#pragma unroll
+                for (int m = 0; m < 4; ++m) { rs8[ai][m] = rstd_of(sq[ai][m]); asm volatile("" : "+v"(rs8[ai][m])); }
+        }
+        asm volatile("" ::: "memory");
+#pragma unroll
+        for (int ah = 0; ah < 4; ++ah) {
+            const int ai = ah >> 1;
+            f32x4 rp[4][4];
+            if (pn < 5) {
+#pragma unroll
+                for (int m = 2 * (ah & 1); m < 2 * (ah & 1) + 2; ++m) { const int row = row0 + ai * HALF + m * 16;
+                    const int pidx = (row < MP) ? (row & (TPS - 1)) : TPS + ((row - MP) & (TSS - 1));
+                    const f32x4* rq = (const f32x4*)(rope + ((size_t)pidx * 32 + dd0) * 2);
+#pragma unroll
+                    for (int j = 0; j < 4; ++j) rp[m][j] = rq[j]; }
+            }
+#pragma unroll
+            for (int m = 2 * (ah & 1); m < 2 * (ah & 1) + 2; ++m) {
                 const int row = row0 + ai * HALF + m * 16;
-                const float rs = row_rstd(ssq, row);
+                const float rs = rs8[ai][m];
                 f32x4 v[2][2];
 #pragma unroll
                 for (int bj = 0; bj < 2; ++bj)
 #pragma unroll
                     for (int n = 0; n < 2; ++n) v[bj][n] = acc[ai][bj][m][n] * rs + bv[bj][n];
                 if (pn < 5) {
-                    const int pidx = (row < MP) ? (row & (TPS - 1)) : TPS + ((row - MP) & (TSS - 1));
-                    const f32x4* rp = (const f32x4*)(rope + ((size_t)pidx * 32 + dd0) * 2);
 #pragma unroll
                     for (int n = 0; n < 2; ++n) {
-                        const f32x4 cs0 = rp[2 * n], cs1 = rp[2 * n + 1];
-                        const float c[4] = {cs0[0], cs0[2], cs1[0], cs1[2]}, s[4] = {cs0[1], cs0[3], cs1[1], cs1[3]};
+                        const f32x4 cs0 = rp[m][2 * n], cs1 = rp[m][2 * n + 1];
+                        const float c[4] = {cs0[0], cs0[2], cs1[0], cs1[2]}, sn[4] = {cs0[1], cs0[3], cs1[1], cs1[3]};
                         const f32x4 x1 = v[0][n], x2 = v[1][n];
 #pragma unroll
-                        for (int i = 0; i < 4; ++i) { v[0][n][i] = x1[i] * c[i] - x2[i] * s[i]; v[1][n][i] = x2[i] * c[i] + x1[i] * s[i]; }
+                        for (int i = 0; i < 4; ++i) { v[0][n][i] = x1[i] * c[i] - x2[i] * sn[i]; v[1][n][i] = x2[i] * c[i] + x1[i] * sn[i]; }
                     }
                 }
                 if (pn < 4) {
@@ -174,8 +241,9 @@
                             for (int n = 0; n < 2; ++n) *(f32x4*)(dst + bj * 32 + 4 * n) = v[bj][n];
                     }
                 }
-                asm volatile("" ::: "memory");
-            }
+            }
+            asm volatile("" ::: "memory");
+        }
     }
 };
 
@@ -217,7 +285,8 @@
 #pragma unroll
                 for (int n = 0; n < 2; ++n) acc[a][b][m][n] = (f32x4){0.f, 0.f, 0.f, 0.f};
     bf16x8 At[4][2], B0[2][2], B1[2][2];
-    const char* cA = (const char*)g.A + (size_t)cur.pm * tstepA + (size_t)cur.pn * pnA; const char* cB = (const char*)g.Bt + (size_t)cur.pn * tstepB;
+    const size_t ksb = (size_t)K * 2;
+    const char* cA = (const char*)g.A + (size_t)cur.pm * tstepA + (size_t)cur.pn * pnA + (size_t)cur.ks * ksb; const char* cB = (const char*)g.Bt + (size_t)cur.pn * tstepB + (size_t)cur.ks * ksb;
     S.a_ready(cur);
     if constexpr (SP2) {
         PG8_STAGE(PG8_SB(0, 0), cB, voffB); PG8_STAGE(PG8_SB(0, 1), cB + hstepB, voffB); PG8_STAGE(PG8_SA(0, 0), cA, voffA); PG8_STAGE(PG8_SA(0, 1), cA + hstepA, voffA);
@@ -234,7 +303,7 @@
     }
     for (;;) {
         const bool has_next = S.next(ui + 1, nxt);
-        const char* nA = has_next ? (const char*)g.A + (size_t)nxt.pm * tstepA + (size_t)nxt.pn * pnA : cA; const char* nB = has_next ? (const char*)g.Bt + (size_t)nxt.pn * tstepB : cB;
+        const char* nA = has_next ? (const char*)g.A + (size_t)nxt.pm * tstepA + (size_t)nxt.pn * pnA + (size_t)nxt.ks * ksb : cA; const char* nB = has_next ? (const char*)g.Bt + (size_t)nxt.pn * tstepB + (size_t)nxt.ks * ksb : cB;
         for (int t = 0; t < nt; t += 2) {
             const bool last = (t == nt - 2);
             const char* a1 = cA + (size_t)(t + 1) * kstep;
@@ -270,7 +339,7 @@
             }
         }
         if constexpr (ALIGN_EPI) { if (wr == 0) PG8_BAR; }
-        if constexpr (!Epi::AFTER_DRAIN) { int le = lane; asm volatile("" : "+v"(le)); E(acc, cur, wr, wc, le & 15, le >> 4); S.done(cur); }
+        if constexpr (!Epi::AFTER_DRAIN) { int le = lane; asm volatile("" : "+v"(le)); E(acc, cur, wr, wc, le & 15, le >> 4, lds + EPI_SCR_OFF, tid); S.done(cur); }
         if (!has_next) break;
 #pragma unroll
         for (int a = 0; a < 2; ++a)
@@ -328,7 +397,9 @@
 constexpr size_t WS_XB = 76 * MiB;
 constexpr size_t WS_H = 110 * MiB;
 constexpr size_t WS_P = WS_H, WS_Q = WS_H, WS_O = WS_H + 34 * MiB, WS_K = WS_H + 68 * MiB, WS_V = WS_H + 77 * MiB;
-constexpr size_t WS_END = 204 * MiB;
+constexpr size_t WS_SLAB = 204 * MiB;
+constexpr int NSPLIT = 11;
+constexpr size_t WS_END = 248 * MiB;
 static_assert(WS_W1 + 4 * W1_BYTES <= WS_W2 && WS_W2 + 4 * W2_BYTES <= WS_XB && WS_XB + (size_t)MT * DM * 2 <= WS_H && WS_H + (size_t)MT * DFF * 2 <= WS_END, "ws map");
 static_assert(WS_V + (size_t)MT * KVD * 2 <= WS_END && WS_K + (size_t)MT * KVD * 2 <= WS_V && WS_O + (size_t)MT * DM * 2 <= WS_K, "ws map 2");
 constexpr int CW_BAR = 4096;
@@ -401,9 +472,9 @@
     LAS unsigned char* lds;
     int tid, lane, wave, vcu, G;
 };
-__device__ __forceinline__ float wave_sum(float v) {
-#pragma unroll
-    for (int o = 1; o < 64; o <<= 1) v += __shfl_xor(v, o);
+__device__ __forceinline__ float wave_sum(float v, int lane) {
+#pragma unroll
+    for (int o = 1; o < 64; o <<= 1) v += pg8::xor_shfl(v, lane, o);
     return v;
 }
 
@@ -419,9 +490,16 @@
         *(GAS v4u*)(WT + (size_t)(drow0 + n) * K + k0 + 8 * c) = o; }
     LDS_WAIT(); asm volatile("" ::: "memory");
 }
+struct Args { const float* in[20]; float* out; unsigned char* ws; int ph_lo, ph_hi; };
+typedef const __attribute__((address_space(4))) Args* ArgsP;
 struct Ptrs {
-    const float *xp, *xs, *spool, *ck, *cv, *n1, *w1in, *w1out, *nmix, *n2, *w2in, *w2out, *poolw, *pscale, *wqkv, *bqkv, *wo, *bo, *sinks, *nfin;
-    float* out; unsigned char* ws;
+    ArgsP ap;
+#define PTR_ACC(name, idx) __device__ __forceinline__ const float* name() const { return ap->in[idx]; }
+    PTR_ACC(xp, 0) PTR_ACC(xs, 1) PTR_ACC(spool, 2) PTR_ACC(ck, 3) PTR_ACC(cv, 4) PTR_ACC(n1, 5) PTR_ACC(w1in, 6) PTR_ACC(w1out, 7) PTR_ACC(nmix, 8) PTR_ACC(n2, 9)
+    PTR_ACC(w2in, 10) PTR_ACC(w2out, 11) PTR_ACC(poolw, 12) PTR_ACC(pscale, 13) PTR_ACC(wqkv, 14) PTR_ACC(bqkv, 15) PTR_ACC(wo, 16) PTR_ACC(bo, 17) PTR_ACC(sinks, 18) PTR_ACC(nfin, 19)
+#undef PTR_ACC
+    __device__ __forceinline__ float* out() const { return ap->out; }
+    __device__ __forceinline__ unsigned char* ws() const { return ap->ws; }
 };
 __device__ __forceinline__ void p0_prologue(const Frame& F, const Ptrs& P) {
     LAS float* scr = (LAS float*)(F.lds + RING_OFF + F.wave * 16384);
@@ -433,29 +511,29 @@
         int r = it;
         if (r < 4 * I_FFN) {
             const int f = r / I_FFN; r -= f * I_FFN; const int layer = f >> 1, second = f & 1;
-            const float* win = (second ? P.w2in : P.w1in) + (size_t)layer * DM * 2 * DFF;
-            const float* wout = (second ? P.w2out : P.w1out) + (size_t)layer * DFF * DM;
-            const float* gn = (second ? P.n2 : P.n1) + layer * DM;
+            const float* win = (second ? P.w2in() : P.w1in()) + (size_t)layer * DM * 2 * DFF;
+            const float* wout = (second ? P.w2out() : P.w1out()) + (size_t)layer * DFF * DM;
+            const float* gn = (second ? P.n2() : P.n1()) + layer * DM;
             if (r < I_W1) { const int nblk = 2 * DFF / 32, kb = r / nblk, nb = r % nblk, j = 32 * nb;
                 const int scol = ((j >> 7) & 1) * DFF + (j >> 8) * 128 + (j & 127);
-                transpose_item(win, 2 * DFF, (bf16*)(P.ws + WS_W1 + f * W1_BYTES), DM, j, scol, 64 * kb, gn, nullptr, 1.0f, scr, F.lane);
+                transpose_item(win, 2 * DFF, (bf16*)(P.ws() + WS_W1 + f * W1_BYTES), DM, j, scol, 64 * kb, gn, nullptr, 1.0f, scr, F.lane);
             } else { r -= I_W1; const int nblk = DM / 32, kb = r / nblk, nb = r % nblk;
-                transpose_item(wout, DM, (bf16*)(P.ws + WS_W2 + f * W2_BYTES), DFF, 32 * nb, 32 * nb, 64 * kb, nullptr, nullptr, 0.5f, scr, F.lane); }
+                transpose_item(wout, DM, (bf16*)(P.ws() + WS_W2 + f * W2_BYTES), DFF, 32 * nb, 32 * nb, 64 * kb, nullptr, nullptr, 0.5f, scr, F.lane); }
             continue;
         }
         r -= 4 * I_FFN;
         if (r < I_QKV) { const int nblk = QKVN / 32, kb = r / nblk, nb = r % nblk, j = 32 * nb;
             const int scol = (j >> 8) * 256 + ((j >> 5) & 3) * 64 + ((j >> 7) & 1) * 32;
-            transpose_item(P.wqkv, QKVN, (bf16*)(P.ws + WS_WQKV), DM, j, scol, 64 * kb, P.nmix + DM, nullptr, 1.0f, scr, F.lane); continue; }
+            transpose_item(P.wqkv(), QKVN, (bf16*)(P.ws() + WS_WQKV), DM, j, scol, 64 * kb, P.nmix() + DM, nullptr, 1.0f, scr, F.lane); continue; }
         r -= I_QKV;
         if (r < I_WO) { const int nblk = DM / 32, kb = r / nblk, nb = r % nblk;
-            transpose_item(P.wo, DM, (bf16*)(P.ws + WS_WO), DM, 32 * nb, 32 * nb, 64 * kb, nullptr, nullptr, 1.0f, scr, F.lane); continue; }
+            transpose_item(P.wo(), DM, (bf16*)(P.ws() + WS_WO), DM, 32 * nb, 32 * nb, 64 * kb, nullptr, nullptr, 1.0f, scr, F.lane); continue; }
         r -= I_WO;
         { const int gi = r >> 5, kb = (r >> 3) & 3, nb = r & 7;
-            transpose_item(P.poolw + (size_t)gi * 65536, 256, (bf16*)(P.ws + WS_WPOOL), 256, gi * 256 + 32 * nb, 32 * nb, 64 * kb, nullptr, P.pscale, 1.0f, scr, F.lane); }
+            transpose_item(P.poolw() + (size_t)gi * 65536, 256, (bf16*)(P.ws() + WS_WPOOL), 256, gi * 256 + 32 * nb, 32 * nb, 64 * kb, nullptr, P.pscale(), 1.0f, scr, F.lane); }
     }
     {
-        float* rope = (float*)(P.ws + WS_ROPE);
+        float* rope = (float*)(P.ws() + WS_ROPE);
         const double r1 = 1.0 / sqrt(sqrt(sqrt(10.0)));
         for (int e = (F.vcu * NWAVES * 64) + F.tid; e < (TPS + TSS) * 32; e += F.G * NWAVES * 64) {
             const int pidx = e >> 5, d = e & 31; const int pos = pidx < TPS ? pidx : PAST + (pidx - TPS);
@@ -466,18 +544,18 @@
         }
     }
     {
-        bf16* XB = (bf16*)(P.ws + WS_XB); float* SSQ = (float*)(P.ws + WS_SSQ);
+        bf16* XB = (bf16*)(P.ws() + WS_XB); float* SSQ = (float*)(P.ws() + WS_SSQ);
         for (int m = gw; m < MT; m += NGW) {
-            const float* xrow = (m < MP) ? P.xp + (size_t)m * DM : P.xs + (size_t)(m - MP) * DM;
+            const float* xrow = (m < MP) ? P.xp() + (size_t)m * DM : P.xs() + (size_t)(m - MP) * DM;
             const GAS f32x4* xr = (const GAS f32x4*)xrow + F.lane;
             f32x4 v[4]; float s = 0.f;
 #pragma unroll
             for (int j = 0; j < 4; ++j) { v[j] = xr[64 * j]; s += (v[j][0] * v[j][0] + v[j][1] * v[j][1]) + (v[j][2] * v[j][2] + v[j][3] * v[j][3]); }
-            s = wave_sum(s);
+            s = wave_sum(s, F.lane);
             GAS unsigned long long* o8 = (GAS unsigned long long*)(XB + (size_t)m * DM) + F.lane;
 #pragma unroll
             for (int j = 0; j < 4; ++j) o8[64 * j] = (unsigned long long)pk2(v[j][0], v[j][1]) | ((unsigned long long)pk2(v[j][2], v[j][3]) << 32);
-            if (F.lane < 16) SSQ[(size_t)m * 16 + F.lane] = (F.lane == 0) ? s : 0.f;
+            if (F.lane < 4) SSQ[(size_t)m * 4 + F.lane] = (F.lane == 0) ? s : 0.f;
         }
     }
 }
@@ -516,12 +594,12 @@
 }
 template <int NROWS>
 __device__ __forceinline__ void pool_unit(const Frame& F, const Ptrs& P, int r0, int tpos0, const float* hist_raw, bool hist_x, float* np_out, int np_t0) {
-    const float* X = P.out + O_Y; const float* SSQ = (const float*)(P.ws + WS_SSQ); bf16* Pm = (bf16*)(P.ws + WS_P);
+    const float* X = P.out() + O_Y; const float* SSQ = (const float*)(P.ws() + WS_SSQ); bf16* Pm = (bf16*)(P.ws() + WS_P);
     LAS float* rs = (LAS float*)(F.lds + RING_OFF);
     __syncthreads();
     if (F.tid < 15 + NROWS) { const int row = r0 - 15 + F.tid; rs[F.tid] = (F.tid >= 15 || hist_x) ? pg8::row_rstd(SSQ, row) : 0.f; }
     __syncthreads();
-    const int c0 = 2 * F.tid; const f32x2 g = *(const f32x2*)(P.nmix + c0);
+    const int c0 = 2 * F.tid; const f32x2 g = *(const f32x2*)(P.nmix() + c0);
     const int gi = F.tid >> 7;
     if (gi == 0) pool_rows<2, NROWS>(X, r0, tpos0, hist_raw, hist_x, rs, g, c0, Pm, np_out, np_t0);
     else if (gi == 1) pool_rows<4, NROWS>(X, r0, tpos0, hist_raw, hist_x, rs, g, c0, Pm, np_out, np_t0);
@@ -531,10 +609,10 @@
 __device__ __forceinline__ void pool_phase(const Frame& F, const Ptrs& P) {
     for (int u = F.vcu; u < MP / 64; u += F.G) {
         const int r0 = u * 64, b = r0 >> 11, t0 = r0 & (TPS - 1);
-        pool_unit<64>(F, P, r0, t0, nullptr, t0 > 0, P.out + O_POOLP + (size_t)b * 15 * DM, TPS - 15);
+        pool_unit<64>(F, P, r0, t0, nullptr, t0 > 0, P.out() + O_POOLP + (size_t)b * 15 * DM, TPS - 15);
     }
     for (int b = F.vcu; b < NSB; b += F.G) {
-        const float* sp = P.spool + (size_t)b * 15 * DM; float* np = P.out + O_POOLS + (size_t)b * 15 * DM;
+        const float* sp = P.spool() + (size_t)b * 15 * DM; float* np = P.out() + O_POOLS + (size_t)b * 15 * DM;
         for (int e = F.tid; e < 7 * DM / 4; e += NWAVES * 64) ((f32x4*)np)[e] = ((const f32x4*)(sp + 8 * DM))[e];
         pool_unit<8>(F, P, MP + b * TSS, PAST, sp, false, np, PAST - 7);
     }
@@ -700,21 +778,21 @@
 }
 
 __device__ __forceinline__ void attn_phase(const Frame& F, const Ptrs& P) {
-    const bf16* Q = (const bf16*)(P.ws + WS_Q); const bf16* K = (const bf16*)(P.ws + WS_K); const bf16* V = (const bf16*)(P.ws + WS_V); bf16* O = (bf16*)(P.ws + WS_O);
+    const bf16* Q = (const bf16*)(P.ws() + WS_Q); const bf16* K = (const bf16*)(P.ws() + WS_K); const bf16* V = (const bf16*)(P.ws() + WS_V); bf16* O = (bf16*)(P.ws() + WS_O);
     constexpr int NPU = NPB * NKV * 32;
     const int per = (NPU + F.G - 1) / F.G;
-    for (int i = 0; i < per; ++i) { const int u = F.vcu * per + i; if (u < NPU) prompt_unit(F, u >> 7, (u >> 5) & 3, u & 31, Q, K, V, O, P.sinks); }
+    for (int i = 0; i < per; ++i) { const int u = F.vcu * per + i; if (u < NPU) prompt_unit(F, u >> 7, (u >> 5) & 3, u & 31, Q, K, V, O, P.sinks()); }
     __syncthreads();
     LAS float* wsf = (LAS float*)(F.lds + RING_OFF + LDS_WS) + F.wave * 64;
     const int gw = F.vcu * NWAVES + F.wave, NGW = F.G * NWAVES;
-    for (int u = gw; u < NSB * NKV; u += NGW) sample_unit(F.lane, u >> 2, u & 3, Q, K, V, P.ck, P.cv, O, P.sinks, wsf);
+    for (int u = gw; u < NSB * NKV; u += NGW) sample_unit(F.lane, u >> 2, u & 3, Q, K, V, P.ck(), P.cv(), O, P.sinks(), wsf);
     {
         constexpr int PER_B = 120 * KVD / 4;
         const int gt = F.vcu * NWAVES * 64 + F.tid, NT = F.G * NWAVES * 64;
         for (int e = gt; e < 2 * NSB * PER_B; e += NT) {
             const int which = e / (NSB * PER_B), r = e - which * (NSB * PER_B), b = r / PER_B, w = r - b * PER_B;
-            const f32x4* src = (const f32x4*)(which ? P.cv : P.ck) + (size_t)b * (128 * KVD / 4) + (8 * KVD / 4) + w;
-            f32x4* dst = (f32x4*)(P.out + (which ? O_VS : O_KS)) + (size_t)b * (128 * KVD / 4) + w;
+            const f32x4* src = (const f32x4*)(which ? P.cv() : P.ck()) + (size_t)b * (128 * KVD / 4) + (8 * KVD / 4) + w;
+            f32x4* dst = (f32x4*)(P.out() + (which ? O_VS : O_KS)) + (size_t)b * (128 * KVD / 4) + w;
             *dst = *src;
         }
     }
@@ -722,11 +800,11 @@
 }
 
 __device__ __forceinline__ void final_phase(const Frame& F, const Ptrs& P) {
-    float* X = P.out + O_Y; const float* SSQ = (const float*)(P.ws + WS_SSQ);
+    float* X = P.out() + O_Y; const float* SSQ = (const float*)(P.ws() + WS_SSQ);
     const int gw = F.vcu * NWAVES + F.wave, NGW = F.G * NWAVES;
     f32x4 gv[4];
 #pragma unroll
-    for (int j = 0; j < 4; ++j) gv[j] = ((const f32x4*)P.nfin)[64 * j + F.lane];
+    for (int j = 0; j < 4; ++j) gv[j] = ((const f32x4*)P.nfin())[64 * j + F.lane];
     for (int m = gw; m < MT; m += NGW) {
         const float rs = pg8::row_rstd(SSQ, m);
         f32x4* xr = (f32x4*)(X + (size_t)m * DM) + F.lane;
@@ -735,8 +813,48 @@
     }
 }
 
-constexpr int NPHASES = 15;
-struct Args { const float* in[20]; float* out; unsigned char* ws; int ph_lo, ph_hi; };
+__device__ __forceinline__ void fix_phase(const Frame& F, const Ptrs& P, const float* xold_s  , float accs) {
+    const f32x4* slab4 = (const f32x4*)(P.ws() + WS_SLAB);
+    float* X = P.out() + O_Y; bf16* XB = (bf16*)(P.ws() + WS_XB); float* SSQ = (float*)(P.ws() + WS_SSQ);
+    LAS float* scr = (LAS float*)(F.lds + RING_OFF);
+    const int wid = F.wave, wr = wid >> 2, wc = wid & 3, fr = F.lane & 15, fq = F.lane >> 4;
+    for (int u = F.vcu; u < 128; u += F.G) {
+        const int t = u >> 3, rg = u & 7, ai = rg >> 2, m = rg & 3, pn = t & 3;
+        f32x4 sum[2][2];
+#pragma unroll
+        for (int bj = 0; bj < 2; ++bj)
+#pragma unroll
+            for (int n = 0; n < 2; ++n) sum[bj][n] = (f32x4){0.f, 0.f, 0.f, 0.f};
+#pragma unroll 4
+        for (int sp = 0; sp < NSPLIT; ++sp) {
+            const f32x4* sl = slab4 + ((size_t)(sp * 16 + t) * 32 + ai * 16 + m * 2) * 512 + F.tid;
+#pragma unroll
+            for (int bj = 0; bj < 2; ++bj)
+#pragma unroll
+                for (int n = 0; n < 2; ++n) sum[bj][n] += sl[(size_t)(bj * 8 + n) * 512];
+        }
+        const int srow = (t >> 2) * 256 + ai * 128 + wr * 64 + m * 16 + fr, row = MP + srow, col0 = pn * 256 + wc * 32 + 4 * fq;
+        const float* xo = xold_s + (size_t)srow * DM + col0; float* xn = X + (size_t)row * DM + col0; bf16* xbp = XB + (size_t)row * DM + col0;
+        float sm = 0.f;
+#pragma unroll
+        for (int bj = 0; bj < 2; ++bj)
+#pragma unroll
+            for (int n = 0; n < 2; ++n) {
+                const f32x4 v = *(const f32x4*)(xo + bj * 128 + n * 16) + sum[bj][n] * accs;
+                *(f32x4*)(xn + bj * 128 + n * 16) = v;
+                *(v2u*)(xbp + bj * 128 + n * 16) = (v2u){pg8::cvt_pk_bf16(v[0], v[1]), pg8::cvt_pk_bf16(v[2], v[3])};
+                sm += (v[0] * v[0] + v[1] * v[1]) + (v[2] * v[2] + v[3] * v[3]);
+            }
+        sm += pg8::xor_shfl(sm, F.lane, 16); sm += pg8::xor_shfl(sm, F.lane, 32);
+        __syncthreads();
+        if (fq == 0) scr[(wr * 16 + fr) * 4 + wc] = sm;
+        __syncthreads();
+        if (F.tid < 32) { const f32x4 p = *(const LAS f32x4*)(scr + F.tid * 4); const int r2 = MP + (t >> 2) * 256 + ai * 128 + (F.tid >> 4) * 64 + m * 16 + (F.tid & 15);
+            SSQ[(size_t)r2 * 4 + pn] = (p[0] + p[1]) + (p[2] + p[3]); }
+    }
+}
+
+constexpr int NPHASES = 19;
 __global__ void __launch_bounds__(NWAVES * 64, 2) mk_fwd(Args args) {
     extern __shared__ __attribute__((aligned(16))) unsigned char lds_raw[];
     {
@@ -745,54 +863,72 @@
         __syncthreads();
     }
     const int lo = args.ph_lo, hi = args.ph_hi;
-    XcdBarrier bar; bar.bar = (unsigned*)(args.ws + WS_CTL) + CW_BAR; bar.x = 0; bar.st = nullptr;
-    if (hi - lo > 1) bar = xcd_barrier_post((unsigned*)(args.ws + WS_CTL) + CW_BAR, (volatile LAS unsigned*)((LAS unsigned char*)lds_raw + MISC_OFF) + 8);
-    for (int ph = lo; ph < hi; ++ph) {
-        int tid = threadIdx.x; asm volatile("" : "+v"(tid));
+    const int wave0 = __builtin_amdgcn_readfirstlane(threadIdx.x >> 6);
+    if (hi - lo > 1) (void)xcd_barrier_post((unsigned*)(args.ws + WS_CTL) + CW_BAR, (volatile LAS unsigned*)((LAS unsigned char*)lds_raw + MISC_OFF) + 8);
+    for (int it = 2 * lo; it < 2 * hi; ++it) {
+        const int ph = it >> 1; const bool dup = (it & 1) != 0;
+        if (dup && !((DUP_MASK >> ph) & 1)) continue;
+        int wv_ = wave0; asm volatile("" : "+s"(wv_));
+        unsigned z_ = 0u; asm volatile("" : "+v"(z_));
+        int tid = wv_ * 64 + (int)__builtin_amdgcn_mbcnt_hi(~0u, __builtin_amdgcn_mbcnt_lo(~0u, z_)); asm volatile("" : "+v"(tid));
         int bx = blockIdx.x, G = gridDim.x; asm volatile("" : "+s"(bx), "+s"(G));
-        const __attribute__((address_space(4))) Args* ap = (const __attribute__((address_space(4))) Args*)__builtin_amdgcn_kernarg_segment_ptr(); asm volatile("" : "+s"(ap));
+        ArgsP ap = (ArgsP)__builtin_amdgcn_kernarg_segment_ptr(); asm volatile("" : "+s"(ap));
         Frame F;
         F.lds = (LAS unsigned char*)lds_raw;
         F.tid = tid; F.lane = tid & 63; F.wave = __builtin_amdgcn_readfirstlane(tid >> 6);
         F.G = G; F.vcu = (G % 8 == 0) ? (bx % 8) * (G / 8) + bx / 8 : bx;
-        Ptrs P;
-        P.xp = ap->in[0]; P.xs = ap->in[1]; P.spool = ap->in[2]; P.ck = ap->in[3]; P.cv = ap->in[4]; P.n1 = ap->in[5]; P.w1in = ap->in[6]; P.w1out = ap->in[7];
-        P.nmix = ap->in[8]; P.n2 = ap->in[9]; P.w2in = ap->in[10]; P.w2out = ap->in[11]; P.poolw = ap->in[12]; P.pscale = ap->in[13]; P.wqkv = ap->in[14]; P.bqkv = ap->in[15];
-        P.wo = ap->in[16]; P.bo = ap->in[17]; P.sinks = ap->in[18]; P.nfin = ap->in[19]; P.out = ap->out; P.ws = ap->ws;
-        unsigned char* ws = P.ws;
+        Ptrs P; P.ap = ap;
+        unsigned char* ws = P.ws();
         bf16* XB = (bf16*)(ws + WS_XB); bf16* Hb = (bf16*)(ws + WS_H); float* SSQ = (float*)(ws + WS_SSQ);
-        float* X = P.out + O_Y;
-        if (ph == 0 && (PHMASK & 1)) {
+        float* X = P.out() + O_Y;
+        const int kind = (ph < 16) ? (int)((0x1876321321543210ull >> (4 * ph)) & 15ull) : (int)((0x932u >> (4 * (ph - 16))) & 15u);
+        const int f = (ph < 4) ? 0 : (ph < 9) ? 1 : (ph < 12) ? 2 : 3;
+        if (kind == 0 && (PHMASK & 1)) {
             p0_prologue(F, P);
-        } else if ((ph == 1 || ph == 5 || ph == 7 || ph == 12) && (PHMASK & 2)) {
-            const int f = (ph == 1) ? 0 : (ph == 5) ? 1 : (ph == 7) ? 2 : 3;
+        } else if (kind == 1 && (PHMASK & 2)) {
             pg8::Gemm g{XB, (const bf16*)(ws + WS_W1 + f * W1_BYTES), MT, 2 * DFF, DM, DM, DM, 0};
             pg8::StaticOrder S; S.init(MT, 2 * DFF, F.G, bx);
-            pg8::EpiSwiglu E{Hb, SSQ};
+            pg8::EpiSwiglu E{(dup && PROBE_NULL_EPI) ? nullptr : Hb, SSQ};
             pg8::gemm_phase<pg8::EpiSwiglu, pg8::StaticOrder, true, true>(F.lds + RING_OFF, g, S, E, F.tid);
-        } else if ((ph == 2 || ph == 6 || ph == 8 || ph == 13 || ph == 4 || ph == 11) && (PHMASK & 4)) {
-            pg8::Gemm g; pg8::EpiRes E;
-            E.xold_lo = X; E.xold_hi = X + (size_t)MP * DM; E.xnew = X; E.xb = XB; E.ssq = SSQ; E.bias = nullptr;
-            if (ph == 4) { g = pg8::Gemm{(const bf16*)(ws + WS_P), (const bf16*)(ws + WS_WPOOL), MT, DM, 256, DM, 256, 256}; }
-            else if (ph == 11) { g = pg8::Gemm{(const bf16*)(ws + WS_O), (const bf16*)(ws + WS_WO), MT, DM, DM, DM, DM, 0}; E.bias = P.bo; }
-            else { const int f = (ph == 2) ? 0 : (ph == 6) ? 1 : (ph == 8) ? 2 : 3;
-                g = pg8::Gemm{Hb, (const bf16*)(ws + WS_W2 + f * W2_BYTES), MT, DM, DFF, DFF, DFF, 0};
-                if (ph == 2) { E.xold_lo = P.xp; E.xold_hi = P.xs; } }
-            pg8::StaticOrder S; S.init(MT, DM, F.G, bx);
+        } else if ((kind == 2 || kind == 5 || kind == 8) && (PHMASK & 4)) {
+            pg8::Gemm g; pg8::EpiRes E; int mrows = MT;
+            E.xold_lo = X; E.xold_hi = X + (size_t)MP * DM; E.xnew = X; E.xb = XB; E.ssq = SSQ; E.bias = nullptr; E.accs = dup ? 0.f : 1.f;
+            if (kind == 5) { g = pg8::Gemm{(const bf16*)(ws + WS_P), (const bf16*)(ws + WS_WPOOL), MT, DM, 256, DM, 256, 256}; }
+            else if (kind == 8) { g = pg8::Gemm{(const bf16*)(ws + WS_O), (const bf16*)(ws + WS_WO), MT, DM, DM, DM, DM, 0}; E.bias = dup ? nullptr : P.bo(); }
+            else { g = pg8::Gemm{Hb, (const bf16*)(ws + WS_W2 + f * W2_BYTES), MP, DM, DFF, DFF, DFF, 0}; mrows = MP;
+                if (f == 0) { E.xold_lo = P.xp(); E.accs = 1.f; } }
+            if (dup && PROBE_NULL_EPI) E.xnew = nullptr;
+            pg8::StaticOrder S; S.init(mrows, DM, F.G, bx);
             pg8::gemm_phase<pg8::EpiRes, pg8::StaticOrder, true, true>(F.lds + RING_OFF, g, S, E, F.tid);
-        } else if (ph == 3 && (PHMASK & 8)) {
+            if (kind == 2) {
+                pg8::Gemm g2{Hb, (const bf16*)(ws + WS_W2 + f * W2_BYTES), MT, DM, 256, DFF, DFF, 0};
+                pg8::SplitOrder S2{bx, 16 * NSPLIT};
+                pg8::EpiSlab E2{(float*)(ws + WS_SLAB)};
+                int tid2 = F.tid; asm volatile("" : "+v"(tid2));
+                pg8::gemm_phase<pg8::EpiSlab, pg8::SplitOrder, true, true>(F.lds + RING_OFF, g2, S2, E2, tid2);
+            }
+        } else if (kind == 3 && (PHMASK & 128)) {
+            fix_phase(F, P, (f == 0) ? P.xs() : X + (size_t)MP * DM, (dup && f != 0) ? 0.f : 1.f);
+        } else if (kind == 4 && (PHMASK & 8)) {
             pool_phase(F, P);
-        } else if (ph == 9 && (PHMASK & 16)) {
+        } else if (kind == 6 && (PHMASK & 16)) {
             pg8::Gemm g{XB, (const bf16*)(ws + WS_WQKV), MT, QKVN, DM, DM, DM, 0};
             pg8::StaticOrder S; S.init(MT, QKVN, F.G, bx);
-            pg8::EpiQKV E{(bf16*)(ws + WS_Q), (bf16*)(ws + WS_K), (bf16*)(ws + WS_V), SSQ, P.bqkv, (const float*)(ws + WS_ROPE), P.out};
+            pg8::EpiQKV E{(bf16*)(ws + WS_Q), (bf16*)(ws + WS_K), (bf16*)(ws + WS_V), SSQ, P.bqkv(), (const float*)(ws + WS_ROPE), P.out()};
             pg8::gemm_phase<pg8::EpiQKV, pg8::StaticOrder, true, true>(F.lds + RING_OFF, g, S, E, F.tid);
-        } else if (ph == 10 && (PHMASK & 32)) {
+        } else if (kind == 7 && (PHMASK & 32)) {
             att::attn_phase(F, P);
-        } else if (ph == 14 && (PHMASK & 64)) {
+        } else if (kind == 9 && (PHMASK & 64)) {
             final_phase(F, P);
         }
-        if (ph + 1 < hi) { XcdBarrier b2 = bar; unsigned* bb = bar.bar; asm volatile("" : "+s"(bb)); b2.bar = bb; xcd_barrier(b2); }
+        {
+            ArgsP aq = (ArgsP)__builtin_amdgcn_kernarg_segment_ptr(); asm volatile("" : "+s"(aq));
+            const int hi2 = aq->ph_hi, lo2 = aq->ph_lo;
+            if ((it + 1 < 2 * hi2 - 1 || (DUP_MASK >> (hi2 - 1)) & 1) && hi2 - lo2 > 1) {
+                XcdBarrier b2; b2.bar = (unsigned*)(aq->ws + WS_CTL) + CW_BAR; b2.x = xb_xcc_id(); b2.st = (volatile LAS unsigned*)((LAS unsigned char*)lds_raw + MISC_OFF) + 8;
+                xcd_barrier(b2);
+            }
+        }
     }
 }
 
```

New measurement: 1.806 ms. 6.1% less time.
